# Kernel tuning notes

Measured on AMD Instinct MI355X. Metric: run time of the kernel, lower is better.

Reference implementation:

```python
"""One inference step of a 1-layer hybrid decoder (Hymba-style parallel head groups).

Each layer does the following.
- h = RMSNorm(x). One combined input projection h @ w_in of shape (D_MODEL, 4096) produces the
  HGRN2 group [q | f | i | g] (4 x 512) and the retention group [q | k | v | g] (4 x 512).
- HGRN2 group (4 heads, expand dim 128). f = lb + (1-lb)*sigmoid(W_f h) and k = 1 - f.
  The state update is S_t = diag(f_t) S_{t-1} + k_t i_t^T and the readout is o_t = S_t^T q_t.
  The readout then gets a per-head RMSNorm and a swish output gate.
- Retention group (4 heads, qk dim 128, v dim 128). Rotary positions are applied to q and k.
  Each head has a fixed decay gamma_h = 1 - 2^(-5-h), giving S_t = gamma S_{t-1} + k_t v_t^T
  and o_t = S_t^T q_t. The readout gets a per-head group norm and a swish gate.
- The two groups are concatenated (1024 wide) and passed through one output projection w_out;
  the result is added to the residual.
- h = RMSNorm(x), then up = h @ w_ffn_in of shape (2*D_FF). A causal depthwise conv of width 3
  over positions is applied to up, then u, g = split and the block output is
  (silu(g) * u) @ w_ffn_out, added to the residual.
- A final RMSNorm is applied after the last layer.
Both recurrences are computed chunkwise; within a chunk the decay is exact per token, so every
token reads exactly the state after itself (per-token causal).

Inputs:
  x_prompt (BATCH, SEQ, D_MODEL), positions 0..SEQ-1, starting from zero state.
  x_sample (DEC_BATCH, DEC_SEQ, D_MODEL), positions PAST_LEN..PAST_LEN+DEC_SEQ-1.
  state_hgrn (DEPTH, DEC_BATCH, H_A, DK_A, DV_A)
  state_ret  (DEPTH, DEC_BATCH, H_B, DK_B, DV_B)
  state_conv (DEPTH, DEC_BATCH, CONV_W-1, 2*D_FF): last 2 up-projected rows.
Returns (y_prompt, y_sample, new_hgrn_prompt, new_ret_prompt, new_conv_prompt,
         new_hgrn_sample, new_ret_sample, new_conv_sample):
  y_prompt (BATCH, SEQ, D_MODEL), y_sample (DEC_BATCH, DEC_SEQ, D_MODEL)
  new_hgrn_* (DEPTH, B, H_A, DK_A, DV_A), new_ret_* (DEPTH, B, H_B, DK_B, DV_B),
  new_conv_* (DEPTH, B, CONV_W-1, 2*D_FF), with B = BATCH or DEC_BATCH.
"""
import jax, jax.numpy as jnp
from jax import lax

D_MODEL = 1024
BATCH = 8
SEQ = 2048
DEPTH = 1
DEC_BATCH = 128
DEC_SEQ = 8
PAST_LEN = 16384

MIX_WIDTH = D_MODEL
A_WIDTH = MIX_WIDTH // 2
B_WIDTH = MIX_WIDTH - A_WIDTH
H_A = 4
DK_A = A_WIDTH // H_A
DV_A = A_WIDTH // H_A
H_B = 4
DK_B = B_WIDTH // H_B
DV_B = B_WIDTH // H_B
IN_WIDTH = 4 * A_WIDTH + 4 * B_WIDTH
D_FF = 2816
CONV_W = 3
CHUNK = 64
ROPE_BASE = 10000.0
EPS = 1e-6


F32 = jnp.float32


def _rmsnorm(x, w):
    xf = x.astype(F32)
    return xf * lax.rsqrt(jnp.mean(xf * xf, axis=-1, keepdims=True) + EPS) * w.astype(F32)


def _groupnorm(x, w):
    xf = x.astype(F32)
    mu = jnp.mean(xf, axis=-1, keepdims=True)
    xc = xf - mu
    return xc * lax.rsqrt(jnp.mean(xc * xc, axis=-1, keepdims=True) + EPS) * w.astype(F32)


def _heads(a, h):
    return a.reshape(a.shape[0], a.shape[1], h, -1)


def _rope(x, pos):
    half = x.shape[-1] // 2
    inv = 1.0 / (ROPE_BASE ** (jnp.arange(half, dtype=F32) / half))
    ang = pos.astype(F32)[:, None] * inv[None, :]
    cos = jnp.cos(ang)[None, :, None, :]
    sin = jnp.sin(ang)[None, :, None, :]
    x1, x2 = x[..., :half], x[..., half:]
    return jnp.concatenate([x1 * cos - x2 * sin, x1 * sin + x2 * cos], axis=-1)


def _chunk_len(t):
    return CHUNK if t % CHUNK == 0 else t


def _to_chunks(a, c):
    nb, nt, h, d = a.shape
    return a.reshape(nb, nt // c, c, h, d).transpose(1, 0, 3, 2, 4)


def _from_chunks(a):
    n, nb, h, c, d = a.shape
    return a.transpose(1, 0, 3, 2, 4).reshape(nb, n * c, h, d)


def _hgrn2_chunked(q, k, log_f, v, s0):
    """S_t = diag(f_t) S_{t-1} + k_t v_t^T, o_t = S_t^T q_t. q,k,log_f (B,T,H,DK); v (B,T,H,DV)."""
    c = _chunk_len(q.shape[1])
    mask = jnp.tril(jnp.ones((c, c), dtype=bool))[:, :, None]

    def step(S, inp):
        qq, kk, gg, vv = inp
        b = jnp.cumsum(gg, axis=2)
        rel = b[:, :, :, None, :] - b[:, :, None, :, :]
        dec = jnp.where(mask, jnp.exp(jnp.where(mask, rel, 0.0)), 0.0)
        scores = jnp.einsum('bhtd,bhsd,bhtsd->bhts', qq, kk, dec)
        o = (jnp.einsum('bhts,bhsv->bhtv', scores, vv)
             + jnp.einsum('bhtd,bhdv->bhtv', qq * jnp.exp(b), S))
        b_last = b[:, :, -1:, :]
        S_new = (jnp.exp(b_last[:, :, 0, :])[..., None] * S
                 + jnp.einsum('bhsd,bhsv->bhdv', kk * jnp.exp(b_last - b), vv))
        return S_new, o

    S, o = lax.scan(step, s0, (_to_chunks(q, c), _to_chunks(k, c), _to_chunks(log_f, c), _to_chunks(v, c)))
    return _from_chunks(o), S


def _retention_chunked(q, k, v, s0, log_gamma):
    """S_t = gamma S_{t-1} + k_t v_t^T, o_t = S_t^T q_t, per-head scalar gamma."""
    c = _chunk_len(q.shape[1])
    idx = jnp.arange(c, dtype=F32)
    rel = idx[:, None] - idx[None, :]
    causal = rel >= 0
    lg = log_gamma[:, None, None]
    dec = jnp.where(causal[None], jnp.exp(jnp.where(causal, rel, 0.0)[None] * lg), 0.0)
    inner = jnp.exp((idx + 1.0)[None, :] * log_gamma[:, None])[..., None]
    sdec = jnp.exp((c - 1.0 - idx)[None, :] * log_gamma[:, None])[..., None]
    cdec = jnp.exp(c * log_gamma)[:, None, None]

    def step(S, inp):
        qq, kk, vv = inp
        scores = jnp.einsum('bhtd,bhsd->bhts', qq, kk) * dec
        o = jnp.einsum('bhts,bhsv->bhtv', scores, vv) + jnp.einsum('bhtd,bhdv->bhtv', qq, S) * inner
        S_new = cdec * S + jnp.einsum('bhsd,bhsv->bhdv', kk * sdec, vv)
        return S_new, o

    S, o = lax.scan(step, s0, (_to_chunks(q, c), _to_chunks(k, c), _to_chunks(v, c)))
    return _from_chunks(o), S


def _token_mix(h, pos, s_a, s_b, w_in, lb, norm_a, norm_b, w_out):
    nb, nt, _ = h.shape
    proj = h @ w_in
    A, Bw = A_WIDTH, B_WIDTH
    qa, fa, ia, ga, qb, kb, vb, gb = jnp.split(
        proj, [A, 2 * A, 3 * A, 4 * A, 4 * A + Bw, 4 * A + 2 * Bw, 4 * A + 3 * Bw], axis=-1)
    lbh = lb.reshape(H_A, DK_A)
    f = lbh + (1.0 - lbh) * jax.nn.sigmoid(_heads(fa.astype(F32), H_A))
    oa, s_a_new = _hgrn2_chunked(_heads(qa.astype(F32), H_A), 1.0 - f, jnp.log(f),
                                 _heads(ia.astype(F32), H_A), s_a.astype(F32))
    oa = _rmsnorm(oa, norm_a) * jax.nn.silu(_heads(ga.astype(F32), H_A))
    log_gamma = jnp.log1p(-jnp.exp2(-5.0 - jnp.arange(H_B, dtype=F32)))
    qr = _rope(_heads(qb.astype(F32), H_B), pos)
    kr = _rope(_heads(kb.astype(F32), H_B), pos) * (DK_B ** -0.5)
    ob, s_b_new = _retention_chunked(qr, kr, _heads(vb.astype(F32), H_B), s_b.astype(F32), log_gamma)
    ob = _groupnorm(ob, norm_b) * jax.nn.silu(_heads(gb.astype(F32), H_B))
    o = jnp.concatenate([oa.reshape(nb, nt, A), ob.reshape(nb, nt, Bw)], axis=-1).astype(h.dtype)
    return o @ w_out, s_a_new, s_b_new


def _conv_ffn(h, buf, w_up, conv_w, conv_b, w_down):
    nt = h.shape[1]
    up = h @ w_up
    ext = jnp.concatenate([buf.astype(up.dtype), up], axis=1)
    c = conv_b + sum(ext[:, j:j + nt] * conv_w[j] for j in range(CONV_W))
    u, g = jnp.split(c, 2, axis=-1)
    return (jax.nn.silu(g) * u) @ w_down, ext[:, nt:]


def _trunk(x, pos, s_a, s_b, s_c, w_norm1, w_in, hgrn_lb, hgrn_norm_w, ret_norm_w, w_out,
           w_norm2, w_ffn_in, conv_w, conv_b, w_ffn_out, w_norm_f):
    lb_all = jnp.cumsum(jax.nn.softmax(hgrn_lb.astype(F32), axis=0), axis=0)
    na, nbs, nc = [], [], []
    for l in range(DEPTH):
        h = _rmsnorm(x, w_norm1[l]).astype(x.dtype)
        mix, sa, sb = _token_mix(h, pos, s_a[l], s_b[l], w_in[l], lb_all[l], hgrn_norm_w[l],
                                 ret_norm_w[l], w_out[l])
        x = x + mix
        h = _rmsnorm(x, w_norm2[l]).astype(x.dtype)
        ff, sc = _conv_ffn(h, s_c[l], w_ffn_in[l], conv_w[l], conv_b[l], w_ffn_out[l])
        x = x + ff
        na.append(sa); nbs.append(sb); nc.append(sc)
    y = _rmsnorm(x, w_norm_f).astype(x.dtype)
    return (y, jnp.stack(na).astype(x.dtype), jnp.stack(nbs).astype(x.dtype),
            jnp.stack(nc).astype(x.dtype))


def setup_inputs(seed: int = 0) -> dict:
    key = jax.random.key(seed)
    ks = jax.random.split(key, 20)
    nrm = jax.random.normal
    return {
        "x_prompt": nrm(ks[0], (BATCH, SEQ, D_MODEL), F32),
        "x_sample": nrm(ks[1], (DEC_BATCH, DEC_SEQ, D_MODEL), F32),
        "state_hgrn": 0.3 * nrm(ks[2], (DEPTH, DEC_BATCH, H_A, DK_A, DV_A), F32),
        "state_ret": 0.3 * nrm(ks[3], (DEPTH, DEC_BATCH, H_B, DK_B, DV_B), F32),
        "state_conv": nrm(ks[4], (DEPTH, DEC_BATCH, CONV_W - 1, 2 * D_FF), F32),
        "w_norm1": 1.0 + 0.02 * nrm(ks[5], (DEPTH, D_MODEL), F32),
        "w_in": nrm(ks[6], (DEPTH, D_MODEL, IN_WIDTH), F32) * D_MODEL ** -0.5,
        "hgrn_lb": 0.1 * nrm(ks[7], (DEPTH + 1, A_WIDTH), F32),
        "hgrn_norm_w": 1.0 + 0.02 * nrm(ks[8], (DEPTH, DV_A), F32),
        "ret_norm_w": 1.0 + 0.02 * nrm(ks[9], (DEPTH, DV_B), F32),
        "w_out": nrm(ks[10], (DEPTH, MIX_WIDTH, D_MODEL), F32) * MIX_WIDTH ** -0.5,
        "w_norm2": 1.0 + 0.02 * nrm(ks[11], (DEPTH, D_MODEL), F32),
        "w_ffn_in": nrm(ks[12], (DEPTH, D_MODEL, 2 * D_FF), F32) * D_MODEL ** -0.5,
        "conv_w": nrm(ks[13], (DEPTH, CONV_W, 2 * D_FF), F32) * CONV_W ** -0.5,
        "conv_b": 0.02 * nrm(ks[14], (DEPTH, 2 * D_FF), F32),
        "w_ffn_out": nrm(ks[15], (DEPTH, D_FF, D_MODEL), F32) * D_FF ** -0.5,
        "w_norm_f": 1.0 + 0.02 * nrm(ks[16], (D_MODEL,), F32),
    }


def reference(x_prompt, x_sample, state_hgrn, state_ret, state_conv, w_norm1, w_in, hgrn_lb,
              hgrn_norm_w, ret_norm_w, w_out, w_norm2, w_ffn_in, conv_w, conv_b, w_ffn_out,
              w_norm_f):
    nbp, ntp, _ = x_prompt.shape
    nts = x_sample.shape[1]
    pos_p = jnp.arange(ntp, dtype=jnp.int32)
    pos_s = PAST_LEN + jnp.arange(nts, dtype=jnp.int32)
    z_a = jnp.zeros((DEPTH, nbp, H_A, DK_A, DV_A), F32)
    z_b = jnp.zeros((DEPTH, nbp, H_B, DK_B, DV_B), F32)
    z_c = jnp.zeros((DEPTH, nbp, CONV_W - 1, 2 * D_FF), x_prompt.dtype)
    y_prompt, ha_p, rb_p, cv_p = _trunk(
        x_prompt, pos_p, z_a, z_b, z_c, w_norm1, w_in, hgrn_lb, hgrn_norm_w, ret_norm_w, w_out,
        w_norm2, w_ffn_in, conv_w, conv_b, w_ffn_out, w_norm_f)
    y_sample, ha_s, rb_s, cv_s = _trunk(
        x_sample, pos_s, state_hgrn, state_ret, state_conv, w_norm1, w_in, hgrn_lb, hgrn_norm_w,
        ret_norm_w, w_out, w_norm2, w_ffn_in, conv_w, conv_b, w_ffn_out, w_norm_f)
    return (y_prompt, y_sample, ha_p, rb_p, cv_p, ha_s, rb_s, cv_s)
```

## Files before the change

kernel.hip:

```cpp
#include <hip/hip_runtime.h>
#include <cstdio>
#include <cstdint>
namespace pg8 {
#define PG8_LAS __attribute__((address_space(3)))
typedef unsigned short bf16_t;
typedef short bf16x8 __attribute__((ext_vector_type(8)));
typedef float f32x4 __attribute__((ext_vector_type(4)));
typedef unsigned u32x4 __attribute__((ext_vector_type(4)));
typedef unsigned u32x2 __attribute__((ext_vector_type(2)));
constexpr int BM = 256, BK = 64, HALF = 128, HTB = HALF * BK * 2  , STAGE_BYTES = 8 * HTB, NXCD = 8, WGM = 8;

__host__ __device__ __forceinline__ int lds_byte(int r, int c) { const int st = (r >> 4) * 2 + (c >> 5), rr = r & 15, cc = c & 31, ob = rr * 64 + cc * 2; return st * 1024 + (ob ^ (((ob >> 9) & 1) << 5)); }
__host__ __device__ __forceinline__ void stage_rc(int b, int& R, int& C) { const int st = b / 1024, sb = b % 1024, swz = sb ^ (((sb >> 9) & 1) << 5); R = (st >> 1) * 16 + swz / 64; C = (st & 1) * 32 + (swz % 64) / 2; }
__host__ __device__ __forceinline__ int perm32(int rho) { const int n = rho >> 4, i = rho & 15; return 8 * (i >> 2) + 4 * n + (i & 3); }

struct Unit { int pm, pn; };
struct Gemm { const bf16_t* A; const bf16_t* Bt; int M, N, K; };

struct StaticOrder {
    int nM, nN, nwg, G, c;
    __host__ __device__ void init(int M, int N, int G_, int c_) { nM = M / BM; nN = N / BM; nwg = nM * nN; G = G_; c = c_; }
    __host__ __device__ bool next(int i, Unit& u) const {
        const long L = (long)i * G + c; if (L >= nwg) return false;
        int wgid = (int)L; { const int q = nwg / NXCD, r = nwg % NXCD, xcd = wgid % NXCD, off = wgid / NXCD; wgid = (xcd < r ? xcd * (q + 1) : r * (q + 1) + (xcd - r) * q) + off; }
        const int nig = WGM * nN, gid = wgid / nig, fm = gid * WGM, gsz = (nM - fm) < WGM ? (nM - fm) : WGM;
        u.pm = fm + ((wgid % nig) % gsz); u.pn = (wgid % nig) / gsz; return true;
    }
    __device__ __forceinline__ void a_ready(const Unit&) const {}
    __device__ __forceinline__ void done(const Unit&) const {}
};
typedef __bf16 bf16x2_t __attribute__((ext_vector_type(2)));
typedef float f32x2_t __attribute__((ext_vector_type(2)));
__device__ __forceinline__ unsigned cvt_pk_bf16(float lo, float hi) { const f32x2_t v = {lo, hi}; return __builtin_bit_cast(unsigned, __builtin_convertvector(v, bf16x2_t)); }
constexpr float RMS_EPS = 1e-6f;
struct EpiScaleBf16 {
    static constexpr bool PERM = true, AFTER_DRAIN = false;
    bf16_t* O; int ldc; const float* ss;
    __device__ __forceinline__ void operator()(const f32x4 (&acc)[2][2][4][2], const Unit& u, int wr, int wc, int fr, int fq) const {
        const int row0 = u.pm * BM + wr * 64 + fr, col0 = u.pn * BM + wc * 32 + 8 * fq;
#pragma unroll
        for (int ai = 0; ai < 2; ++ai)
#pragma unroll
            for (int m = 0; m < 4; ++m) { const int row = row0 + ai * HALF + m * 16; const float r = 1.0f / sqrtf(ss[row] * (1.0f / 1024.0f) + RMS_EPS);
                bf16_t* rowp = O + (size_t)row * ldc + col0;
#pragma unroll
                for (int bj = 0; bj < 2; ++bj) { const f32x4 v0 = acc[ai][bj][m][0] * r, v1 = acc[ai][bj][m][1] * r;
                    u32x4 w; w.x = cvt_pk_bf16(v0[0], v0[1]); w.y = cvt_pk_bf16(v0[2], v0[3]); w.z = cvt_pk_bf16(v1[0], v1[1]); w.w = cvt_pk_bf16(v1[2], v1[3]);
                    *(u32x4*)(rowp + bj * HALF) = w; } }
    }
};
struct EpiResF32 {
    static constexpr bool PERM = false, AFTER_DRAIN = false;
    const float* Xp; const float* Xs; float* out; bf16_t* xb; float* ss;
    __device__ __forceinline__ void operator()(const f32x4 (&acc)[2][2][4][2], const Unit& u, int wr, int wc, int fr, int fq) const {
        const int row0 = u.pm * BM + wr * 64 + fr, col0 = u.pn * BM + wc * 32 + 4 * fq;
        const float* X = u.pm < 64 ? Xp : Xs - (size_t)16384 * 1024;
#pragma unroll
        for (int ai = 0; ai < 2; ++ai)
#pragma unroll
            for (int m = 0; m < 4; ++m) { const int row = row0 + ai * HALF + m * 16; const size_t off = (size_t)row * 1024 + col0; float sq = 0.f;
#pragma unroll
                for (int bj = 0; bj < 2; ++bj)
#pragma unroll
                    for (int n = 0; n < 2; ++n) { const f32x4 x = *(const f32x4*)(X + off + bj * HALF + n * 16) + acc[ai][bj][m][n];
                        *(f32x4*)(out + off + bj * HALF + n * 16) = x; sq += (x[0] * x[0] + x[1] * x[1]) + (x[2] * x[2] + x[3] * x[3]);
                        if (xb) { u32x2 w; w.x = cvt_pk_bf16(x[0], x[1]); w.y = cvt_pk_bf16(x[2], x[3]); *(u32x2*)(xb + off + bj * HALF + n * 16) = w; } }
                sq += __shfl_xor(sq, 16); sq += __shfl_xor(sq, 32);
                if (fq == 0) atomicAdd(ss + row, sq); }
    }
};

__device__ __forceinline__ float fexp2(float x) { return __builtin_amdgcn_exp2f(x); }
__device__ __forceinline__ float flog2(float x) { return __builtin_amdgcn_logf(x); }
__device__ __forceinline__ float frcp(float x) { return __builtin_amdgcn_rcpf(x); }
__device__ __forceinline__ float fsigmoid(float x) { return frcp(1.0f + fexp2(-1.4426950408889634f * x)); }
struct EpiPrep {
    static constexpr bool PERM = true, AFTER_DRAIN = false;
    bf16_t* RB; const float* ss; const float* LB; const float* ROPE; float* DVP; float* DVS;
    __device__ __forceinline__ void operator()(const f32x4 (&acc)[2][2][4][2], const Unit& u, int wr, int wc, int fr, int fq) const {
        asm volatile("" : "+v"(fr), "+v"(fq));
        const int kind = u.pn & 1, hp = u.pn >> 1;
        const int row0 = u.pm * BM + wr * 64 + fr, cp = wc * 32 + 8 * fq;
        const bool smp = u.pm >= 64;
        float r[2][4];
#pragma unroll
        for (int ai = 0; ai < 2; ++ai)
#pragma unroll
            for (int m = 0; m < 4; ++m) r[ai][m] = 1.0f / sqrtf(ss[row0 + ai * HALF + m * 16] * (1.0f / 1024.0f) + RMS_EPS);
        bf16_t* base = RB + (size_t)row0 * 4096 + u.pn * BM + cp;
        if (kind == 1) {
#pragma unroll
            for (int ai = 0; ai < 2; ++ai)
#pragma unroll
                for (int m = 0; m < 4; ++m) { bf16_t* rowp = base + (size_t)(ai * HALF + m * 16) * 4096; const float rr = r[ai][m];
                    { const f32x4 v0 = acc[ai][0][m][0] * rr, v1 = acc[ai][0][m][1] * rr;
                      u32x4 w; w.x = cvt_pk_bf16(v0[0], v0[1]); w.y = cvt_pk_bf16(v0[2], v0[3]); w.z = cvt_pk_bf16(v1[0], v1[1]); w.w = cvt_pk_bf16(v1[2], v1[3]); *(u32x4*)rowp = w; }
                    { f32x4 v0 = acc[ai][1][m][0] * rr, v1 = acc[ai][1][m][1] * rr;
#pragma unroll
                      for (int e = 0; e < 4; ++e) { v0[e] = v0[e] * fsigmoid(v0[e]); v1[e] = v1[e] * fsigmoid(v1[e]); }
                      u32x4 w; w.x = cvt_pk_bf16(v0[0], v0[1]); w.y = cvt_pk_bf16(v0[2], v0[3]); w.z = cvt_pk_bf16(v1[0], v1[1]); w.w = cvt_pk_bf16(v1[2], v1[3]); *(u32x4*)(rowp + HALF) = w; } }
        } else if (hp < 4) {
            float lbv[8];
#pragma unroll
            for (int c = 0; c < 8; ++c) lbv[c] = LB[hp * 128 + cp + c];
#pragma unroll
            for (int ai = 0; ai < 2; ++ai) {
                unsigned Qp[4][4], Kp[4][4];
#pragma unroll
                for (int cpair = 0; cpair < 4; ++cpair) {
                    float qo[2][4], ko[2][4];
#pragma unroll
                    for (int cc = 0; cc < 2; ++cc) { const int c = 2 * cpair + cc, n = c >> 2, e = c & 3;
                        float lf[4], kk[4];
#pragma unroll
                        for (int m = 0; m < 4; ++m) { const float fa = acc[ai][1][m][n][e] * r[ai][m]; const float f = lbv[c] + (1.0f - lbv[c]) * fsigmoid(fa); lf[m] = flog2(f); kk[m] = 1.0f - f; }
                        if (!smp) {
#pragma unroll
                            for (int m = 0; m < 4; ++m) {
#pragma unroll
                                for (int d = 1; d < 16; d <<= 1) { const float t = __shfl_up(lf[m], d, 16); if (fr >= d) lf[m] += t; } }
                            float carry = 0.f;
#pragma unroll
                            for (int m = 0; m < 4; ++m) { lf[m] += carry; carry = __shfl(lf[m], 15, 16); }
                            if (fr == 15) DVP[((size_t)((u.pm * 4 + ai * 2 + wr) * 4 + hp)) * 128 + cp + c] = fexp2(lf[3]);
                        } else {
#pragma unroll
                            for (int m = 0; m < 4; ++m) {
#pragma unroll
                                for (int d = 1; d < 8; d <<= 1) { const float t = __shfl_up(lf[m], d, 8); if ((fr & 7) >= d) lf[m] += t; }
                                if ((fr & 7) == 7) { const int seq = (u.pm - 64) * 32 + ai * 16 + wr * 8 + m * 2 + (fr >> 3); DVS[((size_t)(seq * 4 + hp)) * 128 + cp + c] = fexp2(lf[m]); } }
                        }
#pragma unroll
                        for (int m = 0; m < 4; ++m) { const float eb = fexp2(lf[m]); qo[cc][m] = acc[ai][0][m][n][e] * r[ai][m] * eb; ko[cc][m] = kk[m] * frcp(eb); }
                    }
#pragma unroll
                    for (int m = 0; m < 4; ++m) { Qp[m][cpair] = cvt_pk_bf16(qo[0][m], qo[1][m]); Kp[m][cpair] = cvt_pk_bf16(ko[0][m], ko[1][m]); }
                }
#pragma unroll
                for (int m = 0; m < 4; ++m) { bf16_t* rowp = base + (size_t)(ai * HALF + m * 16) * 4096;
                    u32x4 w; w.x = Qp[m][0]; w.y = Qp[m][1]; w.z = Qp[m][2]; w.w = Qp[m][3]; *(u32x4*)rowp = w;
                    u32x4 k; k.x = Kp[m][0]; k.y = Kp[m][1]; k.z = Kp[m][2]; k.w = Kp[m][3]; *(u32x4*)(rowp + HALF) = k; }
            }
        } else {
            const int h = hp - 4; const float lg = flog2(1.0f - fexp2(-5.0f - (float)h));
            const bool isk = wc >= 2; const int j0 = cp & 63;
            bf16_t* obase = RB + (size_t)row0 * 4096 + u.pn * BM + (isk ? 128 : 0) + j0;
#pragma unroll
            for (int ai = 0; ai < 2; ++ai)
#pragma unroll
                for (int m = 0; m < 4; ++m) { const int row = row0 + ai * HALF + m * 16; const int p = smp ? 2048 + (row & 7) : (row & 2047), tau = smp ? (row & 7) : (row & 63);
                    const float dec = fexp2((float)(tau + 1) * lg); const float sc = (isk ? 0.08838834764831845f * frcp(dec) : dec) * r[ai][m];
                    const f32x4* tp = (const f32x4*)(ROPE + ((size_t)p * 64 + j0) * 2); const f32x4 t0 = tp[0], t1 = tp[1], t2 = tp[2], t3 = tp[3];
                    const float cs[8] = {t0[0], t0[2], t1[0], t1[2], t2[0], t2[2], t3[0], t3[2]}, sn[8] = {t0[1], t0[3], t1[1], t1[3], t2[1], t2[3], t3[1], t3[3]};
                    float o1[8], o2[8];
#pragma unroll
                    for (int c = 0; c < 8; ++c) { const float x1 = acc[ai][0][m][c >> 2][c & 3] * sc, x2 = acc[ai][1][m][c >> 2][c & 3] * sc; o1[c] = x1 * cs[c] - x2 * sn[c]; o2[c] = x1 * sn[c] + x2 * cs[c]; }
                    bf16_t* rowp = obase + (size_t)(ai * HALF + m * 16) * 4096;
                    u32x4 w; w.x = cvt_pk_bf16(o1[0], o1[1]); w.y = cvt_pk_bf16(o1[2], o1[3]); w.z = cvt_pk_bf16(o1[4], o1[5]); w.w = cvt_pk_bf16(o1[6], o1[7]); *(u32x4*)rowp = w;
                    u32x4 k; k.x = cvt_pk_bf16(o2[0], o2[1]); k.y = cvt_pk_bf16(o2[2], o2[3]); k.z = cvt_pk_bf16(o2[4], o2[5]); k.w = cvt_pk_bf16(o2[6], o2[7]); *(u32x4*)(rowp + 64) = k; }
        }
    }
};
template <class Epi, class Sched, bool ALIGN_EPI = false, bool SP2 = false>
__device__ __forceinline__ void gemm_phase(PG8_LAS unsigned char* lds, const Gemm g, const Sched& S, const Epi& E) {
    int tid = threadIdx.x; asm volatile("" : "+v"(tid));
    const int wid = __builtin_amdgcn_readfirstlane(tid >> 6), lane = tid & 63, wr = wid >> 2, wc = wid & 3, fr = lane & 15, fq = lane >> 4;
    const int K = g.K, nt = K / BK;
    unsigned voffA[2], voffB[2];
#pragma unroll
    for (int i = 0; i < 2; ++i) { int R, C; stage_rc(tid * 16 + i * 8192, R, C); const int Rb = Epi::PERM ? ((R & ~31) + perm32(R & 31)) : R;
        voffA[i] = (unsigned)(R * K + C) * 2u; voffB[i] = (unsigned)(Rb * K + C) * 2u; }
    const size_t kstep = (size_t)(BK * 2);
    const size_t hstep = (size_t)HALF * K * 2;
    const size_t tstep = 2 * hstep;
    const unsigned ldsw = (unsigned)wid * 1024u;
    const int aoff = lds_byte(wr * 64 + fr, fq * 8), boff = lds_byte(wc * 32 + fr, fq * 8);
#define PG8_SA(b, h) (((b) * 2 + (h)) * HTB)
#define PG8_SB(b, h) ((4 + (b) * 2 + (h)) * HTB)
#define PG8_STAGE(bufoff, gbase, voff) do { _Pragma("unroll") for (int _i = 0; _i < 2; ++_i) \
        __builtin_amdgcn_global_load_lds((const unsigned*)((const char*)(gbase) + (voff)[_i]), (PG8_LAS unsigned*)(lds + (bufoff) + ldsw + _i * 8192), 16, 0, 0); } while (0)
#define PG8_LDA(dst, b, h) do { _Pragma("unroll") for (int m = 0; m < 4; ++m) _Pragma("unroll") for (int k = 0; k < 2; ++k) dst[m][k] = *(const PG8_LAS bf16x8*)(lds + PG8_SA(b, h) + aoff + m * 2048 + k * 1024); } while (0)
#define PG8_LDB(dst, b, h) do { _Pragma("unroll") for (int n = 0; n < 2; ++n) _Pragma("unroll") for (int k = 0; k < 2; ++k) dst[n][k] = *(const PG8_LAS bf16x8*)(lds + PG8_SB(b, h) + boff + n * 2048 + k * 1024); } while (0)
#define PG8_MMA(ai, bj, At, Bt) do { __builtin_amdgcn_s_setprio(1); _Pragma("unroll") for (int m = 0; m < 4; ++m) _Pragma("unroll") for (int n = 0; n < 2; ++n) _Pragma("unroll") for (int k = 0; k < 2; ++k) \
        acc[ai][bj][m][n] = __builtin_amdgcn_mfma_f32_16x16x32_bf16(Bt[n][k], At[m][k], acc[ai][bj][m][n], 0, 0, 0); __builtin_amdgcn_s_setprio(0); } while (0)
#define PG8_WAIT_V(n) asm volatile("s_waitcnt vmcnt(" #n ")" ::: "memory")
#define PG8_WAIT_L(n) asm volatile("s_waitcnt lgkmcnt(" #n ")" ::: "memory")
#define PG8_BAR __builtin_amdgcn_s_barrier()
#define PG8_SCHED __builtin_amdgcn_sched_barrier(0)
    Unit cur, nxt; int ui = 0;
    if (!S.next(0, cur)) return;
    f32x4 acc[2][2][4][2];
#pragma unroll
    for (int a = 0; a < 2; ++a)
#pragma unroll
        for (int b = 0; b < 2; ++b)
#pragma unroll
            for (int m = 0; m < 4; ++m)
#pragma unroll
                for (int n = 0; n < 2; ++n) acc[a][b][m][n] = (f32x4){0.f, 0.f, 0.f, 0.f};
    bf16x8 At[4][2], B0[2][2], B1[2][2];
    const char* cA = (const char*)g.A + (size_t)cur.pm * tstep; const char* cB = (const char*)g.Bt + (size_t)cur.pn * tstep;
    S.a_ready(cur);
    if constexpr (SP2) {
        PG8_STAGE(PG8_SB(0, 0), cB, voffB); PG8_STAGE(PG8_SB(0, 1), cB + hstep, voffB); PG8_STAGE(PG8_SA(0, 0), cA, voffA); PG8_STAGE(PG8_SA(0, 1), cA + hstep, voffA);
        if (wr == 1) PG8_BAR;
        PG8_WAIT_V(2); PG8_BAR;
        PG8_STAGE(PG8_SB(1, 0), cB + kstep, voffB); PG8_STAGE(PG8_SA(1, 0), cA + kstep, voffA); PG8_STAGE(PG8_SB(1, 1), cB + hstep + kstep, voffB);
        PG8_WAIT_V(6); PG8_BAR;
    } else {
        PG8_STAGE(PG8_SB(0, 0), cB, voffB); PG8_STAGE(PG8_SA(0, 0), cA, voffA); PG8_STAGE(PG8_SB(0, 1), cB + hstep, voffB); PG8_STAGE(PG8_SA(0, 1), cA + hstep, voffA);
        if (wr == 1) PG8_BAR;
        PG8_WAIT_V(4); PG8_BAR;
        PG8_STAGE(PG8_SB(1, 0), cB + kstep, voffB); PG8_STAGE(PG8_SA(1, 0), cA + kstep, voffA); PG8_STAGE(PG8_SB(1, 1), cB + hstep + kstep, voffB);
        PG8_WAIT_V(6); PG8_BAR;
    }
    for (;;) {
        const bool has_next = S.next(ui + 1, nxt);
        const char* nA = has_next ? (const char*)g.A + (size_t)nxt.pm * tstep : cA; const char* nB = has_next ? (const char*)g.Bt + (size_t)nxt.pn * tstep : cB;
        for (int t = 0; t < nt; t += 2) {
            const bool last = (t == nt - 2);
            const char* a1 = cA + (size_t)(t + 1) * kstep;
            const char* a2 = last ? nA : cA + (size_t)(t + 2) * kstep; const char* b2 = last ? nB : cB + (size_t)(t + 2) * kstep;
            const char* a3 = a2 + kstep; const char* b3 = b2 + kstep;
            if (last && has_next) S.a_ready(nxt);
            if constexpr (SP2) {
            PG8_LDB(B0, 0, 0); PG8_LDB(B1, 0, 1); PG8_SCHED; PG8_LDA(At, 0, 0); PG8_STAGE(PG8_SA(1, 1), a1 + hstep, voffA);
            PG8_WAIT_V(8); PG8_WAIT_L(0); PG8_BAR; PG8_MMA(0, 0, At, B0); PG8_MMA(0, 1, At, B1); PG8_BAR; PG8_SCHED;
            PG8_LDA(At, 0, 1); PG8_STAGE(PG8_SB(0, 0), b2, voffB); PG8_STAGE(PG8_SB(0, 1), b2 + hstep, voffB); PG8_STAGE(PG8_SA(0, 0), a2, voffA);
            PG8_WAIT_V(8); PG8_WAIT_L(0); PG8_BAR; PG8_MMA(1, 0, At, B0); PG8_MMA(1, 1, At, B1); PG8_BAR; PG8_SCHED;
            PG8_LDB(B0, 1, 0); PG8_LDB(B1, 1, 1); PG8_SCHED; PG8_LDA(At, 1, 0); PG8_STAGE(PG8_SA(0, 1), a2 + hstep, voffA);
            PG8_WAIT_V(8); PG8_WAIT_L(0); PG8_BAR; PG8_MMA(0, 0, At, B0); PG8_MMA(0, 1, At, B1); PG8_BAR; PG8_SCHED;
            PG8_LDA(At, 1, 1); PG8_STAGE(PG8_SB(1, 0), b3, voffB); PG8_STAGE(PG8_SB(1, 1), b3 + hstep, voffB); PG8_STAGE(PG8_SA(1, 0), a3, voffA);
            PG8_WAIT_V(8); PG8_WAIT_L(0); PG8_BAR; PG8_MMA(1, 0, At, B0); PG8_MMA(1, 1, At, B1); PG8_BAR; PG8_SCHED;
            } else {
            PG8_LDB(B0, 0, 0); PG8_SCHED; PG8_LDA(At, 0, 0); PG8_STAGE(PG8_SA(1, 1), a1 + hstep, voffA);
            PG8_WAIT_L(8); PG8_BAR; PG8_WAIT_L(0); PG8_MMA(0, 0, At, B0); PG8_BAR; PG8_SCHED;
            PG8_LDB(B1, 0, 1); PG8_STAGE(PG8_SB(0, 0), b2, voffB);
            PG8_BAR; PG8_WAIT_L(0); PG8_MMA(0, 1, At, B1); PG8_BAR;
            PG8_LDA(At, 0, 1); PG8_STAGE(PG8_SA(0, 0), a2, voffA);
            PG8_BAR; PG8_WAIT_L(0); PG8_MMA(1, 0, At, B0); PG8_BAR; PG8_SCHED;
            PG8_STAGE(PG8_SB(0, 1), b2 + hstep, voffB);
            PG8_WAIT_V(6); PG8_BAR; PG8_MMA(1, 1, At, B1); PG8_BAR;
            PG8_LDB(B0, 1, 0); PG8_SCHED; PG8_LDA(At, 1, 0); PG8_STAGE(PG8_SA(0, 1), a2 + hstep, voffA);
            PG8_WAIT_L(8); PG8_BAR; PG8_WAIT_L(0); PG8_MMA(0, 0, At, B0); PG8_BAR; PG8_SCHED;
            PG8_LDB(B1, 1, 1); PG8_STAGE(PG8_SB(1, 0), b3, voffB);
            PG8_BAR; PG8_WAIT_L(0); PG8_MMA(0, 1, At, B1); PG8_BAR;
            PG8_LDA(At, 1, 1); PG8_STAGE(PG8_SA(1, 0), a3, voffA);
            PG8_BAR; PG8_WAIT_L(0); PG8_MMA(1, 0, At, B0); PG8_BAR; PG8_SCHED;
            PG8_STAGE(PG8_SB(1, 1), b3 + hstep, voffB);
            PG8_WAIT_V(6); PG8_BAR; PG8_MMA(1, 1, At, B1); PG8_BAR;
            }
        }
        if constexpr (ALIGN_EPI) { if (wr == 0) PG8_BAR; }
        if constexpr (!Epi::AFTER_DRAIN) { E(acc, cur, wr, wc, fr, fq); S.done(cur); }
        if (!has_next) break;
#pragma unroll
        for (int a = 0; a < 2; ++a)
#pragma unroll
            for (int b = 0; b < 2; ++b)
#pragma unroll
                for (int m = 0; m < 4; ++m)
#pragma unroll
                    for (int n = 0; n < 2; ++n) acc[a][b][m][n] = (f32x4){0.f, 0.f, 0.f, 0.f};
        cur = nxt; cA = nA; cB = nB; ++ui;
        if constexpr (ALIGN_EPI) { if (wr == 1) PG8_BAR; }
    }
    PG8_WAIT_V(0);
    if constexpr (!ALIGN_EPI) { if (wr == 0) PG8_BAR; }
    PG8_BAR;
    if constexpr (Epi::AFTER_DRAIN) { E.fused(acc, cur, wr, wc, fr, fq, lds, wid, lane); S.done(cur); }
#undef PG8_SA
#undef PG8_SB
#undef PG8_STAGE
#undef PG8_LDA
#undef PG8_LDB
#undef PG8_MMA
#undef PG8_WAIT_V
#undef PG8_WAIT_L
#undef PG8_BAR
#undef PG8_SCHED
}
}
constexpr int NWAVES = 8;
constexpr int D = 1024, MP = 16384, MS = 1024, M = MP + MS;
constexpr int TP = 2048, NBP = 8, TS = 8, NBS = 128, PAST = 16384;
constexpr int INW = 4096, DFF = 2816, UPW = 5632, HD = 128, NH = 4;
constexpr int NHALF = 2, UPH_W = UPW / NHALF;
constexpr size_t MiB = 1u << 20, KiB = 1024;
constexpr size_t WS_CTL = 0, CTL_ZERO_BYTES = 320 * KiB;
constexpr size_t WS_SS2 = 64 * KiB, WS_SS3 = 192 * KiB;
constexpr size_t WS_WIN = 1 * MiB, WS_WOUT = 9 * MiB, WS_WUP = 11 * MiB, WS_WDN = 22 * MiB;
constexpr size_t WS_ROPE = 28 * MiB;
constexpr size_t WS_SS1 = 30 * MiB;
constexpr size_t WS_LB = 30 * MiB + 96 * KiB;
constexpr size_t WS_DVP = 30 * MiB + 128 * KiB;
constexpr size_t WS_DVS = 30 * MiB + 640 * KiB;
constexpr size_t WS_XB = 32 * MiB;
constexpr size_t WS_PROJ = 66 * MiB;
constexpr size_t WS_OHAT = 202 * MiB;
constexpr size_t WS_UPH = 66 * MiB, WS_ACT = 160 * MiB;
constexpr size_t WS_END = 256 * MiB;
static_assert(WS_WDN + (size_t)D * DFF * 2 <= WS_ROPE && WS_ROPE + 2056 * 64 * 8 <= WS_SS1 && WS_SS1 + M * 4 <= WS_XB && WS_XB + (size_t)M * D * 2 <= WS_PROJ, "ws map 1");
static_assert(WS_PROJ + (size_t)M * INW * 2 <= WS_OHAT && WS_OHAT + (size_t)M * D * 2 <= WS_END && WS_UPH + (size_t)M * UPH_W * 2 <= WS_ACT && WS_ACT + (size_t)M * DFF * 2 <= WS_END, "ws map 2");
constexpr int CW_TMO = 0, CW_CODE = 1, CW_BAR = 4096;
constexpr int RING_OFF = 0, RING_BYTES = 131072;
constexpr int LDSCTL_OFF = RING_BYTES, MISC_OFF = LDSCTL_OFF + 320;
constexpr int LDS_BYTES = 147456;
constexpr int RP_OFF = MISC_OFF + 128, RP_STRIDE = 144, RSTAT_OFF = RP_OFF + 64 * RP_STRIDE, RDVEC_OFF = RSTAT_OFF + 1024, R_END = RDVEC_OFF + 1024;
static_assert(RP_OFF % 16 == 0 && R_END <= LDS_BYTES, "LDS map");
#define GAS __attribute__((address_space(1)))
#define LAS __attribute__((address_space(3)))
typedef unsigned short bf16;
typedef unsigned v4u __attribute__((ext_vector_type(4)));
typedef unsigned v2u __attribute__((ext_vector_type(2)));
typedef float f32x4 __attribute__((ext_vector_type(4)));
typedef GAS unsigned gu32;
#define RLX_AGENT __ATOMIC_RELAXED, __HIP_MEMORY_SCOPE_AGENT
#define LDS_WAIT() asm volatile("s_waitcnt lgkmcnt(0)" ::: "memory")
#define VM_WAIT() asm volatile("s_waitcnt vmcnt(0)" ::: "memory")
__device__ __forceinline__ unsigned f2bf(float f) { unsigned u = __builtin_bit_cast(unsigned, f); return (u + 0x7fffu + ((u >> 16) & 1u)) >> 16; }
__device__ __forceinline__ unsigned pk2(float lo, float hi) { return f2bf(lo) | (f2bf(hi) << 16); }
__device__ __forceinline__ float bf2f(unsigned short h) { return __builtin_bit_cast(float, (unsigned)h << 16); }
__device__ __forceinline__ float bflo(unsigned w) { return __builtin_bit_cast(float, w << 16); }
__device__ __forceinline__ float bfhi(unsigned w) { return __builtin_bit_cast(float, w & 0xffff0000u); }

#define XB_TMO      128
#define XB_XCNT(j)  (256  + 64 * (j))
#define XB_XSUB(j)  (1280 + 64 * (j))
#define XB_XGEN(j)  (2304 + 64 * (j))
#define XB_TOP      3328
#define XB_TOPGEN   3392
#define XCD_BAR_WORDS 3456
#define XB_SPIN_CAP (1u << 18)

__device__ __forceinline__ unsigned xb_ld(unsigned* p)              { return __hip_atomic_load(p, __ATOMIC_RELAXED, __HIP_MEMORY_SCOPE_AGENT); }
__device__ __forceinline__ unsigned xb_add(unsigned* p, unsigned v) { return __hip_atomic_fetch_add(p, v, __ATOMIC_RELAXED, __HIP_MEMORY_SCOPE_AGENT); }
__device__ __forceinline__ unsigned xb_xcc_id() { return (unsigned)__builtin_amdgcn_s_getreg((3 << 11) | 20) & 0xFu; }
#define XB_SPIN(cond, bar) do { unsigned _sp = 0; while (cond) { __builtin_amdgcn_s_sleep(1); \
    if ((++_sp & 255u) == 0u) { if (xb_ld(&(bar)[XB_TMO])) break; if (_sp > XB_SPIN_CAP) { atomicAdd(&(bar)[XB_TMO], 1u); break; } } } } while (0)

struct XcdBarrier {
    unsigned* bar; unsigned x;
    volatile LAS unsigned* st;
};

__device__ __forceinline__ XcdBarrier xcd_barrier_post(unsigned* bar, volatile LAS unsigned* st) {
    XcdBarrier b; b.bar = bar; b.x = xb_xcc_id(); b.st = st;
    if (threadIdx.x == 0) (void)xb_add(&bar[XB_XCNT(b.x)], 1u);
    return b;
}
__device__ __forceinline__ void xcd_barrier_complete(unsigned* bar, unsigned x, unsigned& nloc, unsigned& nx) {
    const unsigned G = gridDim.x * gridDim.y * gridDim.z;
    unsigned sum, cnt, mine, sp = 0u;
    for (;;) {
        sum = 0u; cnt = 0u; mine = 0u;
#pragma unroll
        for (unsigned j = 0; j < 16; ++j) { const unsigned c = xb_ld(&bar[XB_XCNT(j)]); sum += c; cnt += (c > 0u) ? 1u : 0u; mine = (j == x) ? c : mine; }
        if (sum == G) break;
        __builtin_amdgcn_s_sleep(1);
        if ((++sp & 255u) == 0u) { if (xb_ld(&bar[XB_TMO])) break; if (sp > XB_SPIN_CAP) { atomicAdd(&bar[XB_TMO], 1u); break; } }
    }
    nloc = mine > 0u ? mine : 1u; nx = cnt > 0u ? cnt : 1u;
}

__device__ __forceinline__ void xcd_barrier(const XcdBarrier& b) {
    asm volatile("s_waitcnt vmcnt(0)" ::: "memory");
    __syncthreads();
    if (threadIdx.x == 0) {
        unsigned* bar = b.bar;
        __builtin_amdgcn_s_waitcnt(0);
        unsigned nloc = b.st[0], nx = b.st[1];
        if (nloc == 0u) { xcd_barrier_complete(bar, b.x, nloc, nx); b.st[0] = nloc; b.st[1] = nx; }
        const unsigned old = xb_add(&bar[XB_XSUB(b.x)], 1u);
        const unsigned gen = old / nloc;
        if (old + 1u == (gen + 1u) * nloc) {
            __builtin_amdgcn_fence(__ATOMIC_RELEASE, "agent");
            asm volatile("s_waitcnt vmcnt(0)" ::: "memory");
            const unsigned og = xb_add(&bar[XB_TOP], 1u);
            const unsigned tg = og / nx;
            if (og + 1u == (tg + 1u) * nx) xb_add(&bar[XB_TOPGEN], 1u);
            else XB_SPIN(xb_ld(&bar[XB_TOPGEN]) == tg, bar);
            __builtin_amdgcn_fence(__ATOMIC_ACQUIRE, "agent");
            xb_add(&bar[XB_XGEN(b.x)], 1u);
            asm volatile("s_waitcnt vmcnt(0)" ::: "memory");
        } else {
            XB_SPIN(xb_ld(&bar[XB_XGEN(b.x)]) == gen, bar);
            __builtin_amdgcn_fence(__ATOMIC_ACQUIRE, "agent");
            asm volatile("s_waitcnt vmcnt(0)" ::: "memory");
        }
    }
    __syncthreads();
}
#ifndef PH_MASK
#define PH_MASK 127
#endif
__device__ __forceinline__ float wave_sum(float v) {
#pragma unroll
    for (int o = 1; o < 64; o <<= 1) v += __shfl_xor(v, o);
    return v;
}
__device__ __forceinline__ float silu_f(float x) { return x / (1.0f + expf(-x)); }
__device__ __forceinline__ void sincos_acc(double ang, float& c, float& s) {
    const double TWO_OVER_PI = 0.63661977236758134308, PIO2_HI = 1.57079632679489655800e+00, PIO2_LO = 6.12323399573676603587e-17;
    const double q = rint(ang * TWO_OVER_PI);
    double r = fma(-q, PIO2_HI, ang); r = fma(-q, PIO2_LO, r);
    const int n = ((int)q) & 3;
    const double z = r * r;
    const double S1 = -1.66666666666666324348e-01, S2 = 8.33333333332248946124e-03, S3 = -1.98412698298579493134e-04, S4 = 2.75573137070700676789e-06, S5 = -2.50507602534068634195e-08, S6 = 1.58969099521155010221e-10;
    const double C1 = 4.16666666666666019037e-02, C2 = -1.38888888888741095749e-03, C3 = 2.48015872894767294178e-05, C4 = -2.75573143513906633035e-07, C5 = 2.08757232129817482790e-09, C6 = -1.13596475577881948265e-11;
    const double sn = r + r * z * (S1 + z * (S2 + z * (S3 + z * (S4 + z * (S5 + z * S6)))));
    const double cs = 1.0 - 0.5 * z + z * z * (C1 + z * (C2 + z * (C3 + z * (C4 + z * (C5 + z * C6)))));
    double sv, cv;
    if (n == 0) { sv = sn; cv = cs; } else if (n == 1) { sv = cs; cv = -sn; } else if (n == 2) { sv = -sn; cv = -cs; } else { sv = -cs; cv = sn; }
    c = (float)cv; s = (float)sv;
}
__device__ __forceinline__ int up_col_map(int n) { const int g = n >= DFF ? 1 : 0, ch = n - g * DFF; return (ch >> 7) * 256 + g * 128 + (ch & 127); }
__device__ __forceinline__ int in_col_map(int n) {
    const int grp = n >> 11, part = (n >> 9) & 3, h = (n >> 7) & 3, c = n & 127, hp = grp * 4 + h;
    if (part >= 2) return (2 * hp + 1) * 256 + (part - 2) * 128 + c;
    if (grp == 0) return (2 * hp) * 256 + part * 128 + c;
    return (2 * hp) * 256 + (c >> 6) * 128 + part * 64 + (c & 63);
}
template <int MAPMODE>
__device__ __forceinline__ void p0_transpose_item(const float* W, int K, int N, bf16* WT, const float* kscale, LAS float* scr, int item, int lane) {
    const int nblk = N / 32, kb = item / nblk, nb = item % nblk, k0 = 64 * kb, n0 = 32 * nb;
#pragma unroll 8
    for (int i = 0; i < 32; ++i) { const int kk = 2 * i + (lane >> 5); const float sc = kscale ? kscale[k0 + kk] : 1.0f; scr[kk * 33 + (lane & 31)] = W[(size_t)(k0 + kk) * N + n0 + (lane & 31)] * sc; }
    LDS_WAIT(); asm volatile("" ::: "memory");
    const int c = lane & 7;
    const int r0 = MAPMODE == 1 ? up_col_map(n0) : MAPMODE == 2 ? in_col_map(n0) : n0;
#pragma unroll
    for (int j = 0; j < 4; ++j) { const int n = (lane >> 3) + 8 * j; const LAS float* s = scr + (8 * c) * 33 + n;
        v4u o; o.x = pk2(s[0 * 33], s[1 * 33]); o.y = pk2(s[2 * 33], s[3 * 33]); o.z = pk2(s[4 * 33], s[5 * 33]); o.w = pk2(s[6 * 33], s[7 * 33]);
        *(GAS v4u*)(WT + (size_t)(r0 + n) * K + k0 + 8 * c) = o; }
    LDS_WAIT(); asm volatile("" ::: "memory");
}
__device__ __forceinline__ void x_row_to_bf16(const float* xrow, bf16* orow, float* ss, int lane) {
    const GAS f32x4* xr = (const GAS f32x4*)xrow + lane;
    f32x4 v[4]; float s = 0.f;
#pragma unroll
    for (int j = 0; j < 4; ++j) { v[j] = xr[64 * j]; s += (v[j].x * v[j].x + v[j].y * v[j].y) + (v[j].z * v[j].z + v[j].w * v[j].w); }
    s = wave_sum(s);
    if (lane == 0) *ss = s;
    GAS unsigned long long* o8 = (GAS unsigned long long*)orow + lane;
#pragma unroll
    for (int j = 0; j < 4; ++j) o8[64 * j] = (unsigned long long)pk2(v[j].x, v[j].y) | ((unsigned long long)pk2(v[j].z, v[j].w) << 32);
}

typedef short bf16x8 __attribute__((ext_vector_type(8)));
typedef short s16x4 __attribute__((ext_vector_type(4)));
template <int CTRL> __device__ __forceinline__ float dppf(float x) { return __builtin_bit_cast(float, __builtin_amdgcn_update_dpp(0, __builtin_bit_cast(int, x), CTRL, 0xf, 0xf, true)); }
__device__ __forceinline__ float row16_sum(float x) { x += dppf<0xB1>(x); x += dppf<0x4E>(x); x += dppf<0x141>(x); x += dppf<0x140>(x); return x; }
__device__ __forceinline__ unsigned off_b(unsigned row, unsigned ch) { return 256u * row + 16u * (ch ^ (((row & 3) << 2) | ((row >> 2) & 3))); }
__device__ __forceinline__ unsigned row_read_addr_16(unsigned lane, unsigned rb, unsigned s) { return off_b((lane & 15) + 16 * rb, 4 * s + (lane >> 4)); }
__device__ __forceinline__ unsigned tr_read_addr_16(unsigned lane, unsigned c, unsigned ks, unsigned t) {
    const unsigned g = lane >> 4, q = (lane & 15) >> 2, p = lane & 3; return off_b(32 * ks + 8 * g + 4 * t + q, 2 * c + (p >> 1)) + 8 * (p & 1); }
__device__ __forceinline__ s16x4 lds_tr(LAS unsigned char* p) { return __builtin_amdgcn_ds_read_tr16_b64_v4i16((LAS s16x4*)p); }
__device__ __forceinline__ bf16x8 cat8(s16x4 a, s16x4 b) { bf16x8 r; r[0] = a[0]; r[1] = a[1]; r[2] = a[2]; r[3] = a[3]; r[4] = b[0]; r[5] = b[1]; r[6] = b[2]; r[7] = b[3]; return r; }
__device__ __forceinline__ bf16x8 pack8(f32x4 a, f32x4 b) { v4u w; w.x = pg8::cvt_pk_bf16(a[0], a[1]); w.y = pg8::cvt_pk_bf16(a[2], a[3]); w.z = pg8::cvt_pk_bf16(b[0], b[1]); w.w = pg8::cvt_pk_bf16(b[2], b[3]); return __builtin_bit_cast(bf16x8, w); }
#define RBAR() do { asm volatile("s_waitcnt lgkmcnt(0)" ::: "memory"); __builtin_amdgcn_s_barrier(); asm volatile("" ::: "memory"); } while (0)

template <bool RET>
__device__ __forceinline__ void rec_chain(LAS unsigned char* lds, const bf16* RB, const float* DVP, const float* normw, float* s_out, bf16* OHAT, int b, int h) {
    int tid = threadIdx.x; asm volatile("" : "+v"(tid));
    const int w = __builtin_amdgcn_readfirstlane(tid >> 6), l = tid & 63, g = l >> 4, c16 = l & 15;
    const int hp = (RET ? 4 : 0) + h, row_base = b * TP;
    const float dconst = RET ? exp2f(64.0f * log2f(1.0f - exp2f(-5.0f - (float)h))) : 1.0f;
    const float nw = normw[16 * w + c16];
    const bf16* gsrc = RB + (size_t)(row_base + (tid >> 6)) * INW + hp * 512 + (tid & 63) * 8;
    v4u pf[8]; f32x4 pfd = {0.f, 0.f, 0.f, 0.f};
#define REC_LOAD(c) do { _Pragma("unroll") for (int i_ = 0; i_ < 8; ++i_) pf[i_] = *(const v4u*)(gsrc + (size_t)((c) * 64 + 8 * i_) * INW); \
        if (!RET && tid < 32) pfd = *(const f32x4*)(DVP + ((size_t)((b * 32 + (c)) * 4 + h)) * 128 + tid * 4); } while (0)
#define REC_STORE(buf) do { _Pragma("unroll") for (int i_ = 0; i_ < 8; ++i_) *(LAS v4u*)(lds + (buf) * 65536 + ((tid & 63) >> 4) * 16384 + off_b((tid >> 6) + 8 * i_, tid & 15)) = pf[i_]; \
        if (!RET && tid < 32) *(LAS f32x4*)(lds + RDVEC_OFF + (buf) * 512 + tid * 16) = pfd; } while (0)
#define REC_PTILE(buf, ti, si) do { f32x4 a_ = {0.f, 0.f, 0.f, 0.f}; \
        _Pragma("unroll") for (int ks_ = 0; ks_ < 4; ++ks_) { const bf16x8 ak_ = *(const LAS bf16x8*)(lds + (buf) * 65536 + 16384 + row_read_addr_16(l, (si), ks_)); \
            const bf16x8 bq_ = *(const LAS bf16x8*)(lds + (buf) * 65536 + row_read_addr_16(l, (ti), ks_)); a_ = __builtin_amdgcn_mfma_f32_16x16x32_bf16(ak_, bq_, a_, 0, 0, 0); } \
        if ((si) == (ti)) { _Pragma("unroll") for (int r_ = 0; r_ < 4; ++r_) a_[r_] = (4 * g + r_ <= c16) ? a_[r_] : 0.f; } \
        v2u pw_; pw_.x = pg8::cvt_pk_bf16(a_[0], a_[1]); pw_.y = pg8::cvt_pk_bf16(a_[2], a_[3]); \
        *(LAS v2u*)(lds + RP_OFF + (16 * (ti) + c16) * RP_STRIDE + (16 * (si) + 4 * g) * 2) = pw_; } while (0)
#define REC_PHASE1(buf) do { switch (w) { case 0: REC_PTILE(buf, 0, 0); REC_PTILE(buf, 3, 2); break; case 1: REC_PTILE(buf, 1, 0); REC_PTILE(buf, 3, 3); break; case 2: REC_PTILE(buf, 1, 1); break; \
        case 3: REC_PTILE(buf, 2, 0); break; case 4: REC_PTILE(buf, 2, 1); break; case 5: REC_PTILE(buf, 2, 2); break; case 6: REC_PTILE(buf, 3, 0); break; default: REC_PTILE(buf, 3, 1); break; } } while (0)
    f32x4 S[8];
#pragma unroll
    for (int i = 0; i < 8; ++i) S[i] = (f32x4){0.f, 0.f, 0.f, 0.f};
    if (tid < 256) { const int t = tid >> 2, q4 = tid & 3; const int ti = t >> 4; if (ti == 0 || ti == 2) *(LAS v2u*)(lds + RP_OFF + t * RP_STRIDE + (16 * (ti + 1) + 4 * q4) * 2) = (v2u){0u, 0u}; }
    if (tid < 256) *(LAS float*)(lds + RSTAT_OFF + tid * 4) = 0.f;
    REC_LOAD(0); REC_STORE(0);
    RBAR();
    REC_LOAD(1);
    REC_PHASE1(0);
    for (int c = 0; c < 32; ++c) {
        const int buf = c & 1;
        LAS unsigned char* tb = lds + buf * 65536;
        RBAR();
        bf16x8 bv[2];
#pragma unroll
        for (int ks = 0; ks < 2; ++ks) bv[ks] = cat8(lds_tr(tb + 32768 + tr_read_addr_16(l, w, ks, 0)), lds_tr(tb + 32768 + tr_read_addr_16(l, w, ks, 1)));
        f32x4 O[4];
#pragma unroll
        for (int ti = 0; ti < 4; ++ti) O[ti] = (f32x4){0.f, 0.f, 0.f, 0.f};
#pragma unroll
        for (int k4 = 0; k4 < 4; ++k4) {
            const bf16x8 bs = pack8(S[2 * k4], S[2 * k4 + 1]);
#pragma unroll
            for (int ti = 0; ti < 4; ++ti) {
                const s16x4 lo = *(const LAS s16x4*)(tb + off_b(16 * ti + c16, 4 * k4 + (g >> 1)) + 8 * (g & 1)), hi = *(const LAS s16x4*)(tb + off_b(16 * ti + c16, 4 * k4 + 2 + (g >> 1)) + 8 * (g & 1));
                O[ti] = __builtin_amdgcn_mfma_f32_16x16x32_bf16(cat8(lo, hi), bs, O[ti], 0, 0, 0); }
        }
#pragma unroll
        for (int ti = 0; ti < 4; ++ti)
#pragma unroll
            for (int ks = 0; ks < 2; ++ks) if (ks <= (ti >> 1)) {
                const bf16x8 ap = *(const LAS bf16x8*)(lds + RP_OFF + (16 * ti + c16) * RP_STRIDE + (32 * ks + 8 * g) * 2);
                O[ti] = __builtin_amdgcn_mfma_f32_16x16x32_bf16(ap, bv[ks], O[ti], 0, 0, 0); }
#pragma unroll
        for (int i = 0; i < 8; ++i) {
#pragma unroll
            for (int ks = 0; ks < 2; ++ks) { const bf16x8 ak = cat8(lds_tr(tb + 16384 + tr_read_addr_16(l, i, ks, 0)), lds_tr(tb + 16384 + tr_read_addr_16(l, i, ks, 1)));
                S[i] = __builtin_amdgcn_mfma_f32_16x16x32_bf16(ak, bv[ks], S[i], 0, 0, 0); }
            if (RET) S[i] = S[i] * dconst; else S[i] = S[i] * *(const LAS f32x4*)(lds + RDVEC_OFF + buf * 512 + (16 * i + 4 * g) * 4);
            if (i & 1) __builtin_amdgcn_sched_barrier(0);
        }
        LAS float* st = (LAS float*)(lds + RSTAT_OFF + buf * 512);
#pragma unroll
        for (int ti = 0; ti < 4; ++ti)
#pragma unroll
            for (int r = 0; r < 4; ++r) { const float o = O[ti][r]; const float s2 = row16_sum(o * o); float s1 = 0.f; if (RET) s1 = row16_sum(o);
                if (c16 == 0) { if (RET) __hip_atomic_fetch_add(st + 16 * ti + 4 * g + r, s1, __ATOMIC_RELAXED, __HIP_MEMORY_SCOPE_WORKGROUP);
                                __hip_atomic_fetch_add(st + 64 + 16 * ti + 4 * g + r, s2, __ATOMIC_RELAXED, __HIP_MEMORY_SCOPE_WORKGROUP); } }
        if (c + 1 < 32) REC_STORE(buf ^ 1);
        RBAR();
#pragma unroll
        for (int ti = 0; ti < 4; ++ti) {
            const f32x4 m1 = *(const LAS f32x4*)(lds + RSTAT_OFF + buf * 512 + (16 * ti + 4 * g) * 4), m2 = *(const LAS f32x4*)(lds + RSTAT_OFF + buf * 512 + 256 + (16 * ti + 4 * g) * 4);
            const s16x4 gs = lds_tr(tb + 49152 + off_b(16 * ti + 4 * g + (c16 >> 2), 2 * w + ((c16 & 3) >> 1)) + 8 * (c16 & 1));
#pragma unroll
            for (int r = 0; r < 4; ++r) {
                float val;
                if (RET) { const float mu = m1[r] * (1.0f / HD); const float var = fmaxf(m2[r] * (1.0f / HD) - mu * mu, 0.f); val = (O[ti][r] - mu) * (1.0f / sqrtf(var + 1e-6f)); }
                else val = O[ti][r] * (1.0f / sqrtf(m2[r] * (1.0f / HD) + 1e-6f));
                OHAT[(size_t)(row_base + c * 64 + 16 * ti + 4 * g + r) * D + hp * HD + 16 * w + c16] = (bf16)f2bf(val * nw * bf2f((unsigned short)gs[r])); }
        }
        if (tid < 128) *(LAS float*)(lds + RSTAT_OFF + (buf ^ 1) * 512 + tid * 4) = 0.f;
        if (c + 2 < 32) REC_LOAD(c + 2);
        if (c + 1 < 32) REC_PHASE1(buf ^ 1);
    }
#pragma unroll
    for (int i = 0; i < 8; ++i)
#pragma unroll
        for (int r = 0; r < 4; ++r) s_out[(size_t)(16 * i + 4 * g + r) * HD + 16 * w + c16] = S[i][r];
    RBAR();
#undef REC_LOAD
#undef REC_STORE
#undef REC_PTILE
#undef REC_PHASE1
}

__device__ __forceinline__ float group_sum128(float v, LAS float* red, int d) {
#pragma unroll
    for (int o = 32; o > 0; o >>= 1) v += __shfl_xor(v, o);
    __syncthreads();
    if ((d & 63) == 0) red[d >> 6] = v;
    __syncthreads();
    return red[0] + red[1];
}
template <bool RET>
__device__ __forceinline__ void rec_item(LAS float* scr, const bf16* RB, const float* DVS, const float* normw, const float* s_in, float* s_out, bf16* ohat, int seq, int h, int kh, int d) {
    LAS float* sq = scr; LAS float* sk = scr + 128; LAS float* po = scr + 384; LAS float* red = scr + 640 + 2 * kh;
    float S[64];
    { const float* p = s_in + (size_t)(kh * 64) * HD + d;
#pragma unroll
      for (int k8 = 0; k8 < 8; ++k8) {
#pragma unroll
          for (int j = 0; j < 8; ++j) S[8 * k8 + j] = p[j * HD];
          p += 8 * HD; asm volatile("" : "+v"(p)); } }
    const int hp = (RET ? 4 : 0) + h, row0 = MP + seq * TS;
    const float nw = normw[d];
    for (int t = 0; t < TS; ++t) {
        const bf16* pr = RB + (size_t)(row0 + t) * INW + hp * 512;
        const float qv = bf2f(pr[d]), kv = bf2f(pr[128 + d]), v = bf2f(pr[256 + d]), gs = bf2f(pr[384 + d]);
        __syncthreads();
        if (kh == 0) { sq[d] = qv; sk[d] = kv; }
        __syncthreads();
        float o = 0.f;
#pragma unroll
        for (int k = 0; k < 64; ++k) { S[k] = fmaf(sk[kh * 64 + k], v, S[k]); o = fmaf(S[k], sq[kh * 64 + k], o); }
        po[kh * 128 + d] = o;
        __syncthreads();
        o = po[d] + po[128 + d];
        float res;
        if (!RET) { const float ss = group_sum128(o * o, red, d); res = o * (1.0f / sqrtf(ss * (1.0f / HD) + 1e-6f)); }
        else { const float mu = group_sum128(o, red, d) * (1.0f / HD); const float xc = o - mu; const float var = group_sum128(xc * xc, red, d) * (1.0f / HD); res = xc * (1.0f / sqrtf(var + 1e-6f)); }
        if (kh == 0) ohat[(size_t)(row0 + t) * D + hp * HD + d] = (bf16)f2bf(res * nw * gs);
    }
    const float dconst = RET ? exp2f(8.0f * log2f(1.0f - exp2f(-5.0f - (float)h))) : 1.0f;
    __syncthreads();
    if (!RET && kh == 0) sq[d] = DVS[((size_t)(seq * 4 + h)) * 128 + d];
    __syncthreads();
    { float* p = s_out + (size_t)(kh * 64) * HD + d;
#pragma unroll
      for (int k8 = 0; k8 < 8; ++k8) {
#pragma unroll
          for (int j = 0; j < 8; ++j) { const float dd = RET ? dconst : sq[kh * 64 + 8 * k8 + j]; p[j * HD] = S[8 * k8 + j] * dd; }
          p += 8 * HD; asm volatile("" : "+v"(p)); } }
}

struct Args { const float* in[17]; float* out; unsigned char* ws; };
__global__ void __launch_bounds__(NWAVES * 64, 2) hyb_fwd(Args args) {
    extern __shared__ __attribute__((aligned(16))) unsigned char lds_raw[];
    LAS unsigned char* lds = (LAS unsigned char*)lds_raw;
    volatile LAS unsigned* MISC = (volatile LAS unsigned*)(lds + MISC_OFF);
    const int tid = threadIdx.x, lane = tid & 63, wave = __builtin_amdgcn_readfirstlane(tid >> 6);
    const int G = gridDim.x; const int bx = blockIdx.x; const int vcu = (G % 8 == 0) ? (bx % 8) * (G / 8) + bx / 8 : bx;
    unsigned char* ws = args.ws;
    gu32* ctl = (gu32*)(ws + WS_CTL);
    const float* x_prompt = args.in[0]; const float* x_sample = args.in[1]; const float* state_hgrn = args.in[2]; const float* state_ret = args.in[3]; const float* state_conv = args.in[4];
    const float* w_norm1 = args.in[5]; const float* w_in = args.in[6]; const float* hgrn_lb = args.in[7]; const float* hgrn_norm_w = args.in[8]; const float* ret_norm_w = args.in[9];
    const float* w_out = args.in[10]; const float* w_norm2 = args.in[11]; const float* w_ffn_in = args.in[12]; const float* conv_w = args.in[13]; const float* conv_b = args.in[14];
    const float* w_ffn_out = args.in[15]; const float* w_norm_f = args.in[16];
    float* out_y = args.out;
    float* out_hgp = out_y + (size_t)M * D; float* out_rtp = out_hgp + (size_t)NBP * NH * HD * HD; float* out_cvp = out_rtp + (size_t)NBP * NH * HD * HD;
    float* out_hgs = out_cvp + (size_t)NBP * 2 * UPW; float* out_rts = out_hgs + (size_t)NBS * NH * HD * HD; float* out_cvs = out_rts + (size_t)NBS * NH * HD * HD;
    bf16* WIN = (bf16*)(ws + WS_WIN); bf16* WOUT = (bf16*)(ws + WS_WOUT); bf16* WUP = (bf16*)(ws + WS_WUP); bf16* WDN = (bf16*)(ws + WS_WDN);
    float2* ROPE = (float2*)(ws + WS_ROPE); float* LBT = (float*)(ws + WS_LB); float* DVP = (float*)(ws + WS_DVP); float* DVS = (float*)(ws + WS_DVS); float* SS1 = (float*)(ws + WS_SS1); float* SS2 = (float*)(ws + WS_SS2); float* SS3 = (float*)(ws + WS_SS3);
    bf16* XB = (bf16*)(ws + WS_XB); bf16* PROJ = (bf16*)(ws + WS_PROJ); bf16* OHAT = (bf16*)(ws + WS_OHAT); bf16* UPH = (bf16*)(ws + WS_UPH); bf16* ACT = (bf16*)(ws + WS_ACT);

    for (int u = tid; u < (LDS_BYTES - LDSCTL_OFF) / 4; u += NWAVES * 64) ((LAS unsigned*)(lds + LDSCTL_OFF))[u] = 0u;
    __syncthreads();
    XcdBarrier bar = xcd_barrier_post((unsigned*)(ctl + CW_BAR), MISC + 8);
    const int gw = vcu * NWAVES + wave, NGW = G * NWAVES;

#if PH_MASK & 1
    {
        LAS float* scr = (LAS float*)(lds + RING_OFF + wave * 16384);
        constexpr int I_IN = (D / 64) * (INW / 32), I_OUT = (D / 64) * (D / 32), I_UP = (D / 64) * (UPW / 32), I_DN = (DFF / 64) * (D / 32);
        constexpr int NITEMS = I_IN + I_OUT + I_UP + I_DN;
        for (int it = gw; it < NITEMS; it += NGW) {
            int r = it;
            if (r < I_IN) { p0_transpose_item<2>(w_in, D, INW, WIN, w_norm1, scr, r, lane); continue; } r -= I_IN;
            if (r < I_OUT) { p0_transpose_item<0>(w_out, D, D, WOUT, nullptr, scr, r, lane); continue; } r -= I_OUT;
            if (r < I_UP) { p0_transpose_item<1>(w_ffn_in, D, UPW, WUP, w_norm2, scr, r, lane); continue; } r -= I_UP;
            p0_transpose_item<0>(w_ffn_out, DFF, D, WDN, nullptr, scr, r, lane);
        }
        for (int m = gw; m < M; m += NGW) x_row_to_bf16(m < MP ? x_prompt + (size_t)m * D : x_sample + (size_t)(m - MP) * D, XB + (size_t)m * D, SS1 + m, lane);
        if (bx == 0) { const float a0 = hgrn_lb[tid], a1 = hgrn_lb[512 + tid]; const float mx = fmaxf(a0, a1), e0 = expf(a0 - mx), e1 = expf(a1 - mx); LBT[tid] = e0 / (e0 + e1); }
        for (int i = vcu * 512 + tid; i < 2056 * 64; i += G * 512) {
            const int p = i >> 6, j = i & 63; const int pos = p < 2048 ? p : PAST + (p - 2048);
            const double inv = exp2(-(double)j * (13.287712379549449 / 64.0));
            float c, s; sincos_acc((double)pos * inv, c, s); ROPE[i] = make_float2(c, s);
        }
    }
    xcd_barrier(bar);

#endif
#if PH_MASK & 2
    {
        pg8::Gemm g{XB, WIN, M, INW, D}; pg8::StaticOrder S; S.init(M, INW, G, bx);
        pg8::EpiPrep E{PROJ, SS1, LBT, (const float*)ROPE, DVP, DVS};
        pg8::gemm_phase<pg8::EpiPrep, pg8::StaticOrder, true, true>(lds + RING_OFF, g, S, E);
    }
    xcd_barrier(bar);

#endif
#if PH_MASK & 4
    {
        if (bx < 64) {
            const int b = (bx >> 2) & 7, h = bx & 3;
            if (bx < 32) rec_chain<false>(lds, PROJ, DVP, hgrn_norm_w, out_hgp + (size_t)(b * 4 + h) * HD * HD, OHAT, b, h);
            else rec_chain<true>(lds, PROJ, DVP, ret_norm_w, out_rtp + (size_t)(b * 4 + h) * HD * HD, OHAT, b, h);
        } else {
            int t2 = threadIdx.x; asm volatile("" : "+v"(t2));
            const int grp = t2 >> 8, kh = (t2 >> 7) & 1, d = t2 & 127;
            LAS float* scr = (LAS float*)(lds + RING_OFF) + grp * 1024;
            for (int q = bx - 64; q < 512; q += G - 64) {
                if (q < 256) { const int it = q * 2 + grp, seq = it >> 2, h = it & 3;
                    rec_item<false>(scr, PROJ, DVS, hgrn_norm_w, state_hgrn + (size_t)it * HD * HD, out_hgs + (size_t)it * HD * HD, OHAT, seq, h, kh, d); }
                else { const int it = (q - 256) * 2 + grp, seq = it >> 2, h = it & 3;
                    rec_item<true>(scr, PROJ, DVS, ret_norm_w, state_ret + (size_t)it * HD * HD, out_rts + (size_t)it * HD * HD, OHAT, seq, h, kh, d); }
            }
        }
    }
    xcd_barrier(bar);

#endif
#if PH_MASK & 8
    {
        pg8::Gemm g{OHAT, WOUT, M, D, D}; pg8::StaticOrder S; S.init(M, D, G, bx);
        pg8::EpiResF32 E{x_prompt, x_sample, out_y, XB, SS2};
        pg8::gemm_phase<pg8::EpiResF32, pg8::StaticOrder, true, true>(lds + RING_OFF, g, S, E);
    }
    xcd_barrier(bar);

#endif
#if PH_MASK & 16
    for (int half = 0; half < NHALF; ++half) {
        {
            pg8::Gemm g{XB, WUP + (size_t)half * UPH_W * D, M, UPH_W, D}; pg8::StaticOrder S; S.init(M, UPH_W, G, bx);
            pg8::EpiScaleBf16 E{UPH, UPH_W, SS2};
            pg8::gemm_phase<pg8::EpiScaleBf16, pg8::StaticOrder, true, true>(lds + RING_OFF, g, S, E);
        }
        xcd_barrier(bar);
        for (int i = vcu * 512 + tid; i < M * 176; i += G * 512) {
            const int row = i / 176, g8 = i - row * 176, pnl = g8 >> 4, c8 = (g8 & 15) * 8, ch = (half * 11 + pnl) * 128 + c8;
            const bool smp = row >= MP; const int rr = smp ? row - MP : row, T = smp ? TS : TP, b = smp ? rr >> 3 : rr >> 11, t = rr & (T - 1);
            float cu[8], cg[8];
#pragma unroll
            for (int e = 0; e < 8; ++e) { cu[e] = conv_b[ch + e]; cg[e] = conv_b[DFF + ch + e]; }
#pragma unroll
            for (int j = 0; j < 3; ++j) {
                const int tt = t - 2 + j; float eu[8], eg[8];
                if (tt >= 0) { const bf16* p = UPH + (size_t)(row - 2 + j) * UPH_W + pnl * 256 + c8; const v4u a = *(const v4u*)p, bb = *(const v4u*)(p + 128);
#pragma unroll
                    for (int e = 0; e < 4; ++e) { eu[2 * e] = bflo(a[e]); eu[2 * e + 1] = bfhi(a[e]); eg[2 * e] = bflo(bb[e]); eg[2 * e + 1] = bfhi(bb[e]); } }
                else if (smp) { const float* p = state_conv + (size_t)(b * 2 + tt + 2) * UPW + ch;
#pragma unroll
                    for (int e = 0; e < 8; ++e) { eu[e] = p[e]; eg[e] = p[DFF + e]; } }
                else {
#pragma unroll
                    for (int e = 0; e < 8; ++e) { eu[e] = 0.f; eg[e] = 0.f; } }
#pragma unroll
                for (int e = 0; e < 8; ++e) { cu[e] = fmaf(conv_w[j * UPW + ch + e], eu[e], cu[e]); cg[e] = fmaf(conv_w[j * UPW + DFF + ch + e], eg[e], cg[e]); }
                if (j == 2 && t >= T - 2) { float* cs = (smp ? out_cvs : out_cvp) + (size_t)(b * 2 + (t - (T - 2))) * UPW + ch;
#pragma unroll
                    for (int e = 0; e < 8; ++e) { cs[e] = eu[e]; cs[DFF + e] = eg[e]; } }
            }
            v4u o;
#pragma unroll
            for (int e = 0; e < 4; ++e) o[e] = pk2(silu_f(cg[2 * e]) * cu[2 * e], silu_f(cg[2 * e + 1]) * cu[2 * e + 1]);
            *(v4u*)(ACT + (size_t)row * DFF + ch) = o;
        }
        xcd_barrier(bar);
    }

#endif
#if PH_MASK & 32
    {
        pg8::Gemm g{ACT, WDN, M, D, DFF}; pg8::StaticOrder S; S.init(M, D, G, bx);
        pg8::EpiResF32 E{out_y, out_y + (size_t)MP * D, out_y, nullptr, SS3};
        pg8::gemm_phase<pg8::EpiResF32, pg8::StaticOrder, true, true>(lds + RING_OFF, g, S, E);
    }
    xcd_barrier(bar);

#endif
#if PH_MASK & 64
    for (int m = gw; m < M; m += NGW) {
        const float r = 1.0f / sqrtf(SS3[m] * (1.0f / D) + 1e-6f);
        GAS f32x4* xr = (GAS f32x4*)(out_y + (size_t)m * D) + lane; const GAS f32x4* wf = (const GAS f32x4*)w_norm_f + lane;
#pragma unroll
        for (int j = 0; j < 4; ++j) { const f32x4 v = xr[64 * j], w = wf[64 * j]; xr[64 * j] = v * r * w; }
    }
#endif
}

extern "C" void kernel_launch(void* const* d_in, const int* in_sizes, int n_in, void* d_out, int out_size, void* d_ws, size_t ws_size, hipStream_t stream) {
    static int grid = 0;
    if (grid == 0) {
        if (n_in != 17 || ws_size < WS_END) { fprintf(stderr, "kernel_launch: unexpected inputs (n_in %d, ws %zu); nothing launched\n", n_in, ws_size); grid = -1; return; }
        int dev = 0, cus = 0, per_cu = 0;
        if (hipGetDevice(&dev) != hipSuccess || hipDeviceGetAttribute(&cus, hipDeviceAttributeMultiprocessorCount, dev) != hipSuccess) { grid = -1; return; }
        if (hipFuncSetAttribute((const void*)hyb_fwd, hipFuncAttributeMaxDynamicSharedMemorySize, LDS_BYTES) != hipSuccess) { fprintf(stderr, "kernel_launch: hipFuncSetAttribute failed\n"); grid = -1; return; }
        if (hipOccupancyMaxActiveBlocksPerMultiprocessor(&per_cu, (const void*)hyb_fwd, NWAVES * 64, LDS_BYTES) != hipSuccess || per_cu < 1)
            fprintf(stderr, "kernel_launch: note: occupancy query reports %d workgroups per CU\n", per_cu);
        (void)hipGetLastError();
        grid = cus;
    }
    if (grid < 0) return;
    if (hipMemsetAsync((char*)d_ws + WS_CTL, 0, CTL_ZERO_BYTES, stream) != hipSuccess) return;
    Args a{};
    for (int i = 0; i < 17; ++i) a.in[i] = (const float*)d_in[i];
    a.out = (float*)d_out; a.ws = (unsigned char*)d_ws;
    hipLaunchKernelGGL(hyb_fwd, dim3(grid), dim3(NWAVES * 64), LDS_BYTES, stream, a);
}
```

Measured before the change: 1.077 ms.

## Rewrite recurrence phase as unified MFMA chunk core with blocked OHAT layout

Replaces the scalar per-token decode recurrence (rec_item) with the same MFMA chunked core used for prompts. Sample sequences run as single 8-token chunks with state loaded from global memory. The core is restructured to triple-buffer q/k tiles and double-buffer v, P and stats in an enlarged LDS map. It also writes OHAT in a 16-row blocked layout, which the output-projection GEMM reads through a new ABLK addressing mode for its A operand. Debug repeat and ablation macros are added but off by default. The risks are more LDS use, wasted compute on zero-padded sample tiles, and layout coupling between the two phases.

New measurement: 1.018 ms. -5.5%, faster.

```diff
diff --git a/kernel.hip b/kernel.hip
--- a/kernel.hip
+++ b/kernel.hip
@@ -161,7 +161,7 @@
         }
     }
 };
-template <class Epi, class Sched, bool ALIGN_EPI = false, bool SP2 = false>
+template <class Epi, class Sched, bool ALIGN_EPI = false, bool SP2 = false, bool ABLK = false>
 __device__ __forceinline__ void gemm_phase(PG8_LAS unsigned char* lds, const Gemm g, const Sched& S, const Epi& E) {
     int tid = threadIdx.x; asm volatile("" : "+v"(tid));
     const int wid = __builtin_amdgcn_readfirstlane(tid >> 6), lane = tid & 63, wr = wid >> 2, wc = wid & 3, fr = lane & 15, fq = lane >> 4;
@@ -169,8 +169,8 @@
     unsigned voffA[2], voffB[2];
 #pragma unroll
     for (int i = 0; i < 2; ++i) { int R, C; stage_rc(tid * 16 + i * 8192, R, C); const int Rb = Epi::PERM ? ((R & ~31) + perm32(R & 31)) : R;
-        voffA[i] = (unsigned)(R * K + C) * 2u; voffB[i] = (unsigned)(Rb * K + C) * 2u; }
-    const size_t kstep = (size_t)(BK * 2);
+        voffA[i] = ABLK ? (unsigned)(((R >> 4) * (K >> 3) + (C >> 3)) * 256 + (R & 15) * 16) : (unsigned)(R * K + C) * 2u; voffB[i] = (unsigned)(Rb * K + C) * 2u; }
+    const size_t kstep = (size_t)(BK * 2), kstepA = ABLK ? (size_t)(BK / 8) * 256 : kstep;
     const size_t hstep = (size_t)HALF * K * 2;
     const size_t tstep = 2 * hstep;
     const unsigned ldsw = (unsigned)wid * 1024u;
@@ -205,13 +205,13 @@
         PG8_STAGE(PG8_SB(0, 0), cB, voffB); PG8_STAGE(PG8_SB(0, 1), cB + hstep, voffB); PG8_STAGE(PG8_SA(0, 0), cA, voffA); PG8_STAGE(PG8_SA(0, 1), cA + hstep, voffA);
         if (wr == 1) PG8_BAR;
         PG8_WAIT_V(2); PG8_BAR;
-        PG8_STAGE(PG8_SB(1, 0), cB + kstep, voffB); PG8_STAGE(PG8_SA(1, 0), cA + kstep, voffA); PG8_STAGE(PG8_SB(1, 1), cB + hstep + kstep, voffB);
+        PG8_STAGE(PG8_SB(1, 0), cB + kstep, voffB); PG8_STAGE(PG8_SA(1, 0), cA + kstepA, voffA); PG8_STAGE(PG8_SB(1, 1), cB + hstep + kstep, voffB);
         PG8_WAIT_V(6); PG8_BAR;
     } else {
         PG8_STAGE(PG8_SB(0, 0), cB, voffB); PG8_STAGE(PG8_SA(0, 0), cA, voffA); PG8_STAGE(PG8_SB(0, 1), cB + hstep, voffB); PG8_STAGE(PG8_SA(0, 1), cA + hstep, voffA);
         if (wr == 1) PG8_BAR;
         PG8_WAIT_V(4); PG8_BAR;
-        PG8_STAGE(PG8_SB(1, 0), cB + kstep, voffB); PG8_STAGE(PG8_SA(1, 0), cA + kstep, voffA); PG8_STAGE(PG8_SB(1, 1), cB + hstep + kstep, voffB);
+        PG8_STAGE(PG8_SB(1, 0), cB + kstep, voffB); PG8_STAGE(PG8_SA(1, 0), cA + kstepA, voffA); PG8_STAGE(PG8_SB(1, 1), cB + hstep + kstep, voffB);
         PG8_WAIT_V(6); PG8_BAR;
     }
     for (;;) {
@@ -219,9 +219,9 @@
         const char* nA = has_next ? (const char*)g.A + (size_t)nxt.pm * tstep : cA; const char* nB = has_next ? (const char*)g.Bt + (size_t)nxt.pn * tstep : cB;
         for (int t = 0; t < nt; t += 2) {
             const bool last = (t == nt - 2);
-            const char* a1 = cA + (size_t)(t + 1) * kstep;
-            const char* a2 = last ? nA : cA + (size_t)(t + 2) * kstep; const char* b2 = last ? nB : cB + (size_t)(t + 2) * kstep;
-            const char* a3 = a2 + kstep; const char* b3 = b2 + kstep;
+            const char* a1 = cA + (size_t)(t + 1) * kstepA;
+            const char* a2 = last ? nA : cA + (size_t)(t + 2) * kstepA; const char* b2 = last ? nB : cB + (size_t)(t + 2) * kstep;
+            const char* a3 = a2 + kstepA; const char* b3 = b2 + kstep;
             if (last && has_next) S.a_ready(nxt);
             if constexpr (SP2) {
             PG8_LDB(B0, 0, 0); PG8_LDB(B1, 0, 1); PG8_SCHED; PG8_LDA(At, 0, 0); PG8_STAGE(PG8_SA(1, 1), a1 + hstep, voffA);
@@ -305,8 +305,8 @@
 constexpr int CW_TMO = 0, CW_CODE = 1, CW_BAR = 4096;
 constexpr int RING_OFF = 0, RING_BYTES = 131072;
 constexpr int LDSCTL_OFF = RING_BYTES, MISC_OFF = LDSCTL_OFF + 320;
-constexpr int LDS_BYTES = 147456;
-constexpr int RP_OFF = MISC_OFF + 128, RP_STRIDE = 144, RSTAT_OFF = RP_OFF + 64 * RP_STRIDE, RDVEC_OFF = RSTAT_OFF + 1024, R_END = RDVEC_OFF + 1024;
+constexpr int LDS_BYTES = 163840;
+constexpr int RQK_OFF = 0, RV_OFF = 98304, RP_OFF = MISC_OFF + 128, RP_STRIDE = 144, RP_BYTES = 64 * RP_STRIDE, RSTAT_OFF = RP_OFF + 2 * RP_BYTES, RSTAT_BYTES = 4096, RDVEC_OFF = RSTAT_OFF + 2 * RSTAT_BYTES, R_END = RDVEC_OFF + 1536;
 static_assert(RP_OFF % 16 == 0 && R_END <= LDS_BYTES, "LDS map");
 #define GAS __attribute__((address_space(1)))
 #define LAS __attribute__((address_space(3)))
@@ -394,6 +394,16 @@
 #ifndef PH_MASK
 #define PH_MASK 127
 #endif
+#ifndef REP_MASK
+#define REP_MASK 0
+#endif
+#define REPS(k) ((((REP_MASK) >> (k)) & 1) + 1)
+#ifndef REP_ABL
+#define REP_ABL 0
+#endif
+#ifndef REP_SEL
+#define REP_SEL 3
+#endif
 __device__ __forceinline__ float wave_sum(float v) {
 #pragma unroll
     for (int o = 1; o < 64; o <<= 1) v += __shfl_xor(v, o);
@@ -451,7 +461,7 @@
 typedef short s16x4 __attribute__((ext_vector_type(4)));
 template <int CTRL> __device__ __forceinline__ float dppf(float x) { return __builtin_bit_cast(float, __builtin_amdgcn_update_dpp(0, __builtin_bit_cast(int, x), CTRL, 0xf, 0xf, true)); }
 __device__ __forceinline__ float row16_sum(float x) { x += dppf<0xB1>(x); x += dppf<0x4E>(x); x += dppf<0x141>(x); x += dppf<0x140>(x); return x; }
-__device__ __forceinline__ unsigned off_b(unsigned row, unsigned ch) { return 256u * row + 16u * (ch ^ (((row & 3) << 2) | ((row >> 2) & 3))); }
+__device__ __forceinline__ unsigned off_b(unsigned row, unsigned ch) { return 2048u * (row >> 3) + 512u * (ch >> 2) + 64u * (row & 7) + 16u * ((ch & 3) ^ ((row >> 2) & 3)); }
 __device__ __forceinline__ unsigned row_read_addr_16(unsigned lane, unsigned rb, unsigned s) { return off_b((lane & 15) + 16 * rb, 4 * s + (lane >> 4)); }
 __device__ __forceinline__ unsigned tr_read_addr_16(unsigned lane, unsigned c, unsigned ks, unsigned t) {
     const unsigned g = lane >> 4, q = (lane & 15) >> 2, p = lane & 3; return off_b(32 * ks + 8 * g + 4 * t + q, 2 * c + (p >> 1)) + 8 * (p & 1); }
@@ -460,150 +470,160 @@
 __device__ __forceinline__ bf16x8 pack8(f32x4 a, f32x4 b) { v4u w; w.x = pg8::cvt_pk_bf16(a[0], a[1]); w.y = pg8::cvt_pk_bf16(a[2], a[3]); w.z = pg8::cvt_pk_bf16(b[0], b[1]); w.w = pg8::cvt_pk_bf16(b[2], b[3]); return __builtin_bit_cast(bf16x8, w); }
 #define RBAR() do { asm volatile("s_waitcnt lgkmcnt(0)" ::: "memory"); __builtin_amdgcn_s_barrier(); asm volatile("" ::: "memory"); } while (0)
 
-template <bool RET>
-__device__ __forceinline__ void rec_chain(LAS unsigned char* lds, const bf16* RB, const float* DVP, const float* normw, float* s_out, bf16* OHAT, int b, int h) {
+template <bool RET, bool SMP, int ABL = 0>
+__device__ __forceinline__ void rec_core(LAS unsigned char* lds, const bf16* RB, const float* DV, const float* normw, const float* s_in, float* s_out, bf16* OHAT, bf16* dummy, int h, int first, int stride, int count) {
+    constexpr int NT = SMP ? 1 : 4, NKS = SMP ? 1 : 2, NQK = SMP ? 1 : 4, NV = SMP ? 1 : 2;
     int tid = threadIdx.x; asm volatile("" : "+v"(tid));
     const int w = __builtin_amdgcn_readfirstlane(tid >> 6), l = tid & 63, g = l >> 4, c16 = l & 15;
-    const int hp = (RET ? 4 : 0) + h, row_base = b * TP;
-    const float dconst = RET ? exp2f(64.0f * log2f(1.0f - exp2f(-5.0f - (float)h))) : 1.0f;
-    const float nw = normw[16 * w + c16];
-    const bf16* gsrc = RB + (size_t)(row_base + (tid >> 6)) * INW + hp * 512 + (tid & 63) * 8;
-    v4u pf[8]; f32x4 pfd = {0.f, 0.f, 0.f, 0.f};
-#define REC_LOAD(c) do { _Pragma("unroll") for (int i_ = 0; i_ < 8; ++i_) pf[i_] = *(const v4u*)(gsrc + (size_t)((c) * 64 + 8 * i_) * INW); \
-        if (!RET && tid < 32) pfd = *(const f32x4*)(DVP + ((size_t)((b * 32 + (c)) * 4 + h)) * 128 + tid * 4); } while (0)
-#define REC_STORE(buf) do { _Pragma("unroll") for (int i_ = 0; i_ < 8; ++i_) *(LAS v4u*)(lds + (buf) * 65536 + ((tid & 63) >> 4) * 16384 + off_b((tid >> 6) + 8 * i_, tid & 15)) = pf[i_]; \
-        if (!RET && tid < 32) *(LAS f32x4*)(lds + RDVEC_OFF + (buf) * 512 + tid * 16) = pfd; } while (0)
-#define REC_PTILE(buf, ti, si) do { f32x4 a_ = {0.f, 0.f, 0.f, 0.f}; \
-        _Pragma("unroll") for (int ks_ = 0; ks_ < 4; ++ks_) { const bf16x8 ak_ = *(const LAS bf16x8*)(lds + (buf) * 65536 + 16384 + row_read_addr_16(l, (si), ks_)); \
-            const bf16x8 bq_ = *(const LAS bf16x8*)(lds + (buf) * 65536 + row_read_addr_16(l, (ti), ks_)); a_ = __builtin_amdgcn_mfma_f32_16x16x32_bf16(ak_, bq_, a_, 0, 0, 0); } \
+    const int hp = (RET ? 4 : 0) + h;
+    const float dconst = RET ? exp2f((SMP ? 8.0f : 64.0f) * log2f(1.0f - exp2f(-5.0f - (float)h))) : 1.0f;
+    const f32x4 nw = *(const f32x4*)(normw + 16 * w + 4 * g);
+    const unsigned q_ = c16 >> 2, p_l = c16 & 3, p1_ = p_l >> 1;
+    unsigned KB[2][2], VB[2], QB[2];
+#pragma unroll
+    for (int t = 0; t < 2; ++t) {
+#pragma unroll
+        for (int ib = 0; ib < 2; ++ib) KB[t][ib] = 2048u * g + 64u * q_ + 8u * (p_l & 1) + 256u * t + 32u * (ib ^ (g & 1)) + 16u * (p1_ ^ t);
+        VB[t] = 2048u * g + 64u * q_ + 8u * (p_l & 1) + 256u * t + 32u * ((w & 1) ^ (g & 1)) + 16u * (p1_ ^ t) + 512u * (w >> 1);
+    }
+    const unsigned RR = 2048u * (c16 >> 3) + 64u * (c16 & 7) + 16u * (g ^ ((c16 >> 2) & 3));
+#pragma unroll
+    for (int e = 0; e < 2; ++e) QB[e] = 2048u * (c16 >> 3) + 64u * (c16 & 7) + 16u * ((2 * e + (g >> 1)) ^ ((c16 >> 2) & 3)) + 8u * (g & 1);
+    const unsigned WQ = 2048u * (tid >> 8) + 512u * ((tid & 15) >> 2) + 64u * ((tid >> 5) & 7) + 16u * ((tid & 3) ^ ((tid >> 7) & 3)) + 16384u * ((tid & 31) >> 4);
+    const unsigned WV = 2048u * (tid >> 7) + 512u * ((tid & 15) >> 2) + 64u * ((tid >> 4) & 7) + 16u * ((tid & 3) ^ ((tid >> 6) & 3));
+    const unsigned PW = RP_STRIDE * c16 + 8u * g, PR = RP_STRIDE * c16 + 16u * g;
+#define REC_ROW0(c) (SMP ? MP + (((first) + (c) * (stride)) >> 2) * TS : (first) * TP + (c) * 64)
+#define REC_HEAD(c) (SMP ? (((first) + (c) * (stride)) & 3) : h)
+    v4u pq[NQK], pv[NV]; v2u pg[NT]; f32x4 pfd = {0.f, 0.f, 0.f, 0.f};
+    const bool ldq = SMP ? tid < 256 : true, ldv = SMP ? tid < 128 : true;
+    const unsigned qoff = ((unsigned)(SMP ? (tid >> 5) & 7 : tid >> 5) * INW + (tid & 31) * 8) * 2u, voff = ((unsigned)(SMP ? (tid >> 4) & 7 : tid >> 4) * INW + 256 + (tid & 15) * 8) * 2u;
+    const unsigned goff = ((unsigned)(SMP ? (c16 & 7) : c16) * INW + 384 + 16 * w + 4 * g) * 2u, ooff = (unsigned)(2 * w + (g >> 1)) * 256u + (unsigned)c16 * 16u + (g & 1) * 8u;
+#define REC_UB(c) ((const char*)RB + ((size_t)REC_ROW0(c) * INW + (RET ? 2048 : 0) + REC_HEAD(c) * 512) * 2)
+#define REC_LOADQK(c) do { { const char* ub_ = REC_UB(c); \
+        _Pragma("unroll") for (int i_ = 0; i_ < NQK; ++i_) pq[i_] = *(const v4u*)(ub_ + (size_t)i_ * (16 * INW * 2) + qoff); } \
+        if (!RET) pfd = *(const f32x4*)(DV + (SMP ? (size_t)((first) + (c) * (stride)) : (size_t)(((first) * 32 + (c)) * 4 + h)) * 128 + (tid & 31) * 4); } while (0)
+#define REC_STOREQK(c) do { if (ldq) { _Pragma("unroll") for (int i_ = 0; i_ < NQK; ++i_) *(LAS v4u*)(lds + RQK_OFF + ((c) % 3) * 32768 + WQ + 4096 * i_) = pq[i_]; } \
+        if (!RET && tid < 32) *(LAS f32x4*)(lds + RDVEC_OFF + ((c) % 3) * 512 + tid * 16) = pfd; } while (0)
+#define REC_LOADV(c) do { { const char* ub_ = REC_UB(c); \
+        _Pragma("unroll") for (int i_ = 0; i_ < NV; ++i_) pv[i_] = *(const v4u*)(ub_ + (size_t)i_ * (32 * INW * 2) + voff); } } while (0)
+#define REC_STOREV(c) do { if (ldv) { _Pragma("unroll") for (int i_ = 0; i_ < NV; ++i_) *(LAS v4u*)(lds + RV_OFF + ((c) & 1) * 16384 + WV + 8192 * i_) = pv[i_]; } } while (0)
+#define REC_LOADG(c) do { const char* ub_ = REC_UB(c); \
+        _Pragma("unroll") for (int ti_ = 0; ti_ < NT; ++ti_) pg[ti_] = *(const v2u*)(ub_ + (size_t)ti_ * (16 * INW * 2) + goff); } while (0)
+#define REC_PTILE(slot, pb, ti, si) do { f32x4 a_ = {0.f, 0.f, 0.f, 0.f}; \
+        _Pragma("unroll") for (int ks_ = 0; ks_ < 4; ++ks_) { const bf16x8 ak_ = *(const LAS bf16x8*)(lds + RQK_OFF + (slot) * 32768 + 16384 + RR + 4096 * (si) + 512 * ks_); \
+            const bf16x8 bq_ = *(const LAS bf16x8*)(lds + RQK_OFF + (slot) * 32768 + RR + 4096 * (ti) + 512 * ks_); a_ = __builtin_amdgcn_mfma_f32_16x16x32_bf16(ak_, bq_, a_, 0, 0, 0); } \
         if ((si) == (ti)) { _Pragma("unroll") for (int r_ = 0; r_ < 4; ++r_) a_[r_] = (4 * g + r_ <= c16) ? a_[r_] : 0.f; } \
         v2u pw_; pw_.x = pg8::cvt_pk_bf16(a_[0], a_[1]); pw_.y = pg8::cvt_pk_bf16(a_[2], a_[3]); \
-        *(LAS v2u*)(lds + RP_OFF + (16 * (ti) + c16) * RP_STRIDE + (16 * (si) + 4 * g) * 2) = pw_; } while (0)
-#define REC_PHASE1(buf) do { switch (w) { case 0: REC_PTILE(buf, 0, 0); REC_PTILE(buf, 3, 2); break; case 1: REC_PTILE(buf, 1, 0); REC_PTILE(buf, 3, 3); break; case 2: REC_PTILE(buf, 1, 1); break; \
-        case 3: REC_PTILE(buf, 2, 0); break; case 4: REC_PTILE(buf, 2, 1); break; case 5: REC_PTILE(buf, 2, 2); break; case 6: REC_PTILE(buf, 3, 0); break; default: REC_PTILE(buf, 3, 1); break; } } while (0)
-    f32x4 S[8];
-#pragma unroll
-    for (int i = 0; i < 8; ++i) S[i] = (f32x4){0.f, 0.f, 0.f, 0.f};
-    if (tid < 256) { const int t = tid >> 2, q4 = tid & 3; const int ti = t >> 4; if (ti == 0 || ti == 2) *(LAS v2u*)(lds + RP_OFF + t * RP_STRIDE + (16 * (ti + 1) + 4 * q4) * 2) = (v2u){0u, 0u}; }
-    if (tid < 256) *(LAS float*)(lds + RSTAT_OFF + tid * 4) = 0.f;
-    REC_LOAD(0); REC_STORE(0);
+        *(LAS v2u*)(lds + RP_OFF + (pb) * RP_BYTES + PW + 2304 * (ti) + 32 * (si)) = pw_; } while (0)
+#define REC_PHASE1(slot, pb) do { if (SMP) { if (w == 0) REC_PTILE(slot, pb, 0, 0); } else { switch (w) { case 0: REC_PTILE(slot, pb, 0, 0); REC_PTILE(slot, pb, 3, 2); break; case 1: REC_PTILE(slot, pb, 1, 0); REC_PTILE(slot, pb, 3, 3); break; \
+        case 2: REC_PTILE(slot, pb, 1, 1); break; case 3: REC_PTILE(slot, pb, 2, 0); break; case 4: REC_PTILE(slot, pb, 2, 1); break; case 5: REC_PTILE(slot, pb, 2, 2); break; case 6: REC_PTILE(slot, pb, 3, 0); break; default: REC_PTILE(slot, pb, 3, 1); break; } } } while (0)
+    f32x4 S[8], Sn[8];
+    if (tid < 256) { const int t = tid >> 2, q4 = tid & 3; const int ti = t >> 4; if (ti == 0 || ti == 2) { *(LAS v2u*)(lds + RP_OFF + t * RP_STRIDE + (16 * (ti + 1) + 4 * q4) * 2) = (v2u){0u, 0u}; *(LAS v2u*)(lds + RP_OFF + RP_BYTES + t * RP_STRIDE + (16 * (ti + 1) + 4 * q4) * 2) = (v2u){0u, 0u}; } }
+    if (SMP) { for (int q = tid; q < 8 * 24 * 16; q += 512) { const int slot = q / (24 * 16), rr = 8 + (q / 16) % 24, ch = q & 15;
+            const int base = slot < 6 ? RQK_OFF + (slot >> 1) * 32768 + (slot & 1) * 16384 : RV_OFF + (slot - 6) * 16384; *(LAS v4u*)(lds + base + off_b(rr, ch)) = (v4u){0u, 0u, 0u, 0u}; } }
+    if (!SMP) {
+#pragma unroll
+        for (int i = 0; i < 8; ++i) S[i] = (f32x4){0.f, 0.f, 0.f, 0.f};
+    }
+#define REC_LOADS(dst, c) do { const float* p_ = s_in + (size_t)((first) + (c) * (stride)) * HD * HD + (size_t)(4 * g) * HD + 16 * w + c16; \
+        _Pragma("unroll") for (int i_ = 0; i_ < 8; ++i_) { _Pragma("unroll") for (int r_ = 0; r_ < 4; ++r_) dst[i_][r_] = p_[(16 * i_ + r_) * HD]; } } while (0)
+    const int last = count - 1; const bool never = count > (1 << 20);
+#define ABL_ON(bit) (!(ABL & (bit)) || never)
+    REC_LOADQK(0); REC_LOADV(0); REC_STOREQK(0); REC_STOREV(0);
+    { const int c1 = last < 1 ? last : 1; REC_LOADQK(c1); REC_STOREQK(1); }
+    if (SMP) REC_LOADS(S, 0);
     RBAR();
-    REC_LOAD(1);
-    REC_PHASE1(0);
-    for (int c = 0; c < 32; ++c) {
-        const int buf = c & 1;
-        LAS unsigned char* tb = lds + buf * 65536;
+    REC_PHASE1(0, 0);
+    RBAR();
+#pragma clang loop unroll(disable)
+    for (int c = 0; c < count; ++c) {
+        const int c1 = c + 1 < count ? c + 1 : last, c2 = c + 2 < count ? c + 2 : last;
+        if (ABL_ON(4)) { REC_LOADQK(c2); REC_LOADV(c1); REC_LOADG(c); }
+        if (SMP) REC_LOADS(Sn, c1);
+        LAS unsigned char* qb = lds + RQK_OFF + (c % 3) * 32768; LAS unsigned char* vb = lds + RV_OFF + (c & 1) * 16384; LAS unsigned char* pb = lds + RP_OFF + (c & 1) * RP_BYTES;
+        const float dcur = (RET && SMP) ? exp2f(8.0f * log2f(1.0f - exp2f(-5.0f - (float)REC_HEAD(c)))) : dconst;
+        bf16x8 bv[NKS];
+#pragma unroll
+        for (int ks = 0; ks < NKS; ++ks) bv[ks] = cat8(lds_tr(vb + VB[0] + 8192 * ks), lds_tr(vb + VB[1] + 8192 * ks));
+        f32x4 O[NT];
+#pragma unroll
+        for (int ti = 0; ti < NT; ++ti) O[ti] = (f32x4){0.f, 0.f, 0.f, 0.f};
+        if (ABL_ON(16))
+#pragma unroll
+        for (int k4 = 0; k4 < 4; ++k4) {
+            const bf16x8 as = pack8(S[2 * k4], S[2 * k4 + 1]);
+#pragma unroll
+            for (int ti = 0; ti < NT; ++ti) {
+                const s16x4 lo = *(const LAS s16x4*)(qb + QB[0] + 4096 * ti + 512 * k4), hi = *(const LAS s16x4*)(qb + QB[1] + 4096 * ti + 512 * k4);
+                O[ti] = __builtin_amdgcn_mfma_f32_16x16x32_bf16(as, cat8(lo, hi), O[ti], 0, 0, 0); }
+        }
+#pragma unroll
+        for (int ti = 0; ti < NT; ++ti)
+#pragma unroll
+            for (int ks = 0; ks < NKS; ++ks) if (ks <= (ti >> 1)) {
+                const bf16x8 bp = *(const LAS bf16x8*)(pb + PR + 2304 * ti + 64 * ks);
+                O[ti] = __builtin_amdgcn_mfma_f32_16x16x32_bf16(bv[ks], bp, O[ti], 0, 0, 0); }
+        if (ABL_ON(8))
+#pragma unroll
+        for (int i = 0; i < 8; ++i) {
+#pragma unroll
+            for (int ks = 0; ks < NKS; ++ks) { const bf16x8 ak = cat8(lds_tr(qb + 16384 + KB[0][i & 1] + 8192 * ks + 512 * (i >> 1)), lds_tr(qb + 16384 + KB[1][i & 1] + 8192 * ks + 512 * (i >> 1)));
+                S[i] = __builtin_amdgcn_mfma_f32_16x16x32_bf16(ak, bv[ks], S[i], 0, 0, 0); }
+            if (RET) S[i] = S[i] * dcur; else S[i] = S[i] * *(const LAS f32x4*)(lds + RDVEC_OFF + (c % 3) * 512 + (16 * i + 4 * g) * 4);
+            if (i & 1) __builtin_amdgcn_sched_barrier(0);
+        }
+        if (SMP) {
+            float* p_ = s_out + (size_t)(first + c * stride) * HD * HD + (size_t)(4 * g) * HD + 16 * w + c16;
+#pragma unroll
+            for (int i = 0; i < 8; ++i) {
+#pragma unroll
+                for (int r = 0; r < 4; ++r) p_[(16 * i + r) * HD] = S[i][r]; }
+#pragma unroll
+            for (int i = 0; i < 8; ++i) S[i] = Sn[i];
+        }
+        { LAS float* st = (LAS float*)(lds + RSTAT_OFF + (c & 1) * RSTAT_BYTES);
+#pragma unroll
+          for (int ti = 0; ti < NT; ++ti) { const f32x4 o = O[ti]; float s2 = (o[0] * o[0] + o[1] * o[1]) + (o[2] * o[2] + o[3] * o[3]), s1 = (o[0] + o[1]) + (o[2] + o[3]);
+              s2 += __shfl_xor(s2, 16); s2 += __shfl_xor(s2, 32); if (RET) { s1 += __shfl_xor(s1, 16); s1 += __shfl_xor(s1, 32); }
+              if (g == 0 && ABL_ON(1)) { st[512 + (16 * ti + c16) * 8 + w] = s2; if (RET) st[(16 * ti + c16) * 8 + w] = s1; } } }
+        if (ABL_ON(32)) REC_PHASE1((c + 1) % 3, (c + 1) & 1);
+        REC_STOREQK(c + 2);
+        REC_STOREV(c + 1);
         RBAR();
-        bf16x8 bv[2];
-#pragma unroll
-        for (int ks = 0; ks < 2; ++ks) bv[ks] = cat8(lds_tr(tb + 32768 + tr_read_addr_16(l, w, ks, 0)), lds_tr(tb + 32768 + tr_read_addr_16(l, w, ks, 1)));
-        f32x4 O[4];
-#pragma unroll
-        for (int ti = 0; ti < 4; ++ti) O[ti] = (f32x4){0.f, 0.f, 0.f, 0.f};
-#pragma unroll
-        for (int k4 = 0; k4 < 4; ++k4) {
-            const bf16x8 bs = pack8(S[2 * k4], S[2 * k4 + 1]);
-#pragma unroll
-            for (int ti = 0; ti < 4; ++ti) {
-                const s16x4 lo = *(const LAS s16x4*)(tb + off_b(16 * ti + c16, 4 * k4 + (g >> 1)) + 8 * (g & 1)), hi = *(const LAS s16x4*)(tb + off_b(16 * ti + c16, 4 * k4 + 2 + (g >> 1)) + 8 * (g & 1));
-                O[ti] = __builtin_amdgcn_mfma_f32_16x16x32_bf16(cat8(lo, hi), bs, O[ti], 0, 0, 0); }
-        }
-#pragma unroll
-        for (int ti = 0; ti < 4; ++ti)
-#pragma unroll
-            for (int ks = 0; ks < 2; ++ks) if (ks <= (ti >> 1)) {
-                const bf16x8 ap = *(const LAS bf16x8*)(lds + RP_OFF + (16 * ti + c16) * RP_STRIDE + (32 * ks + 8 * g) * 2);
-                O[ti] = __builtin_amdgcn_mfma_f32_16x16x32_bf16(ap, bv[ks], O[ti], 0, 0, 0); }
-#pragma unroll
-        for (int i = 0; i < 8; ++i) {
-#pragma unroll
-            for (int ks = 0; ks < 2; ++ks) { const bf16x8 ak = cat8(lds_tr(tb + 16384 + tr_read_addr_16(l, i, ks, 0)), lds_tr(tb + 16384 + tr_read_addr_16(l, i, ks, 1)));
-                S[i] = __builtin_amdgcn_mfma_f32_16x16x32_bf16(ak, bv[ks], S[i], 0, 0, 0); }
-            if (RET) S[i] = S[i] * dconst; else S[i] = S[i] * *(const LAS f32x4*)(lds + RDVEC_OFF + buf * 512 + (16 * i + 4 * g) * 4);
-            if (i & 1) __builtin_amdgcn_sched_barrier(0);
-        }
-        LAS float* st = (LAS float*)(lds + RSTAT_OFF + buf * 512);
-#pragma unroll
-        for (int ti = 0; ti < 4; ++ti)
-#pragma unroll
-            for (int r = 0; r < 4; ++r) { const float o = O[ti][r]; const float s2 = row16_sum(o * o); float s1 = 0.f; if (RET) s1 = row16_sum(o);
-                if (c16 == 0) { if (RET) __hip_atomic_fetch_add(st + 16 * ti + 4 * g + r, s1, __ATOMIC_RELAXED, __HIP_MEMORY_SCOPE_WORKGROUP);
-                                __hip_atomic_fetch_add(st + 64 + 16 * ti + 4 * g + r, s2, __ATOMIC_RELAXED, __HIP_MEMORY_SCOPE_WORKGROUP); } }
-        if (c + 1 < 32) REC_STORE(buf ^ 1);
-        RBAR();
-#pragma unroll
-        for (int ti = 0; ti < 4; ++ti) {
-            const f32x4 m1 = *(const LAS f32x4*)(lds + RSTAT_OFF + buf * 512 + (16 * ti + 4 * g) * 4), m2 = *(const LAS f32x4*)(lds + RSTAT_OFF + buf * 512 + 256 + (16 * ti + 4 * g) * 4);
-            const s16x4 gs = lds_tr(tb + 49152 + off_b(16 * ti + 4 * g + (c16 >> 2), 2 * w + ((c16 & 3) >> 1)) + 8 * (c16 & 1));
-#pragma unroll
-            for (int r = 0; r < 4; ++r) {
-                float val;
-                if (RET) { const float mu = m1[r] * (1.0f / HD); const float var = fmaxf(m2[r] * (1.0f / HD) - mu * mu, 0.f); val = (O[ti][r] - mu) * (1.0f / sqrtf(var + 1e-6f)); }
-                else val = O[ti][r] * (1.0f / sqrtf(m2[r] * (1.0f / HD) + 1e-6f));
-                OHAT[(size_t)(row_base + c * 64 + 16 * ti + 4 * g + r) * D + hp * HD + 16 * w + c16] = (bf16)f2bf(val * nw * bf2f((unsigned short)gs[r])); }
-        }
-        if (tid < 128) *(LAS float*)(lds + RSTAT_OFF + (buf ^ 1) * 512 + tid * 4) = 0.f;
-        if (c + 2 < 32) REC_LOAD(c + 2);
-        if (c + 1 < 32) REC_PHASE1(buf ^ 1);
-    }
-#pragma unroll
-    for (int i = 0; i < 8; ++i)
-#pragma unroll
-        for (int r = 0; r < 4; ++r) s_out[(size_t)(16 * i + 4 * g + r) * HD + 16 * w + c16] = S[i][r];
+        { LAS float* st = (LAS float*)(lds + RSTAT_OFF + (c & 1) * RSTAT_BYTES);
+          const int row0_ = REC_ROW0(c);
+          char* ob = (char*)OHAT + ((size_t)(row0_ >> 4) * 128 + (RET ? 64 : 0) + REC_HEAD(c) * 16) * 256 + (SMP ? (row0_ & 8) * 16 : 0);
+          if (SMP && c16 >= 8) ob = (char*)dummy;
+#pragma unroll
+          for (int ti = 0; ti < NT; ++ti) {
+              const f32x4 a2 = *(const LAS f32x4*)(st + 512 + (16 * ti + c16) * 8), b2 = *(const LAS f32x4*)(st + 512 + (16 * ti + c16) * 8 + 4);
+              const float m2 = ((a2[0] + a2[1]) + (a2[2] + a2[3])) + ((b2[0] + b2[1]) + (b2[2] + b2[3])); float mu = 0.f, rs;
+              if (RET) { const f32x4 a1 = *(const LAS f32x4*)(st + (16 * ti + c16) * 8), b1 = *(const LAS f32x4*)(st + (16 * ti + c16) * 8 + 4);
+                  mu = (((a1[0] + a1[1]) + (a1[2] + a1[3])) + ((b1[0] + b1[1]) + (b1[2] + b1[3]))) * (1.0f / HD); rs = __builtin_amdgcn_rsqf(fmaxf(m2 * (1.0f / HD) - mu * mu, 0.f) + 1e-6f); }
+              else rs = __builtin_amdgcn_rsqf(m2 * (1.0f / HD) + 1e-6f);
+              const f32x4 o = (O[ti] - mu) * rs * nw;
+              v2u ow; ow.x = pg8::cvt_pk_bf16(o[0] * bflo(pg[ti].x), o[1] * bfhi(pg[ti].x)); ow.y = pg8::cvt_pk_bf16(o[2] * bflo(pg[ti].y), o[3] * bfhi(pg[ti].y));
+              if (ABL_ON(2)) *(v2u*)(ob + (size_t)ti * (128 * 256) + ooff) = ow; } }
+    }
+    if (!SMP) {
+#pragma unroll
+        for (int i = 0; i < 8; ++i)
+#pragma unroll
+            for (int r = 0; r < 4; ++r) s_out[(size_t)(16 * i + 4 * g + r) * HD + 16 * w + c16] = S[i][r];
+    }
     RBAR();
-#undef REC_LOAD
-#undef REC_STORE
+#undef ABL_ON
+#undef REC_ROW0
+#undef REC_UB
+#undef REC_HEAD
+#undef REC_LOADQK
+#undef REC_STOREQK
+#undef REC_LOADV
+#undef REC_STOREV
+#undef REC_LOADG
+#undef REC_LOADS
 #undef REC_PTILE
 #undef REC_PHASE1
-}
-
-__device__ __forceinline__ float group_sum128(float v, LAS float* red, int d) {
-#pragma unroll
-    for (int o = 32; o > 0; o >>= 1) v += __shfl_xor(v, o);
-    __syncthreads();
-    if ((d & 63) == 0) red[d >> 6] = v;
-    __syncthreads();
-    return red[0] + red[1];
-}
-template <bool RET>
-__device__ __forceinline__ void rec_item(LAS float* scr, const bf16* RB, const float* DVS, const float* normw, const float* s_in, float* s_out, bf16* ohat, int seq, int h, int kh, int d) {
-    LAS float* sq = scr; LAS float* sk = scr + 128; LAS float* po = scr + 384; LAS float* red = scr + 640 + 2 * kh;
-    float S[64];
-    { const float* p = s_in + (size_t)(kh * 64) * HD + d;
-#pragma unroll
-      for (int k8 = 0; k8 < 8; ++k8) {
-#pragma unroll
-          for (int j = 0; j < 8; ++j) S[8 * k8 + j] = p[j * HD];
-          p += 8 * HD; asm volatile("" : "+v"(p)); } }
-    const int hp = (RET ? 4 : 0) + h, row0 = MP + seq * TS;
-    const float nw = normw[d];
-    for (int t = 0; t < TS; ++t) {
-        const bf16* pr = RB + (size_t)(row0 + t) * INW + hp * 512;
-        const float qv = bf2f(pr[d]), kv = bf2f(pr[128 + d]), v = bf2f(pr[256 + d]), gs = bf2f(pr[384 + d]);
-        __syncthreads();
-        if (kh == 0) { sq[d] = qv; sk[d] = kv; }
-        __syncthreads();
-        float o = 0.f;
-#pragma unroll
-        for (int k = 0; k < 64; ++k) { S[k] = fmaf(sk[kh * 64 + k], v, S[k]); o = fmaf(S[k], sq[kh * 64 + k], o); }
-        po[kh * 128 + d] = o;
-        __syncthreads();
-        o = po[d] + po[128 + d];
-        float res;
-        if (!RET) { const float ss = group_sum128(o * o, red, d); res = o * (1.0f / sqrtf(ss * (1.0f / HD) + 1e-6f)); }
-        else { const float mu = group_sum128(o, red, d) * (1.0f / HD); const float xc = o - mu; const float var = group_sum128(xc * xc, red, d) * (1.0f / HD); res = xc * (1.0f / sqrtf(var + 1e-6f)); }
-        if (kh == 0) ohat[(size_t)(row0 + t) * D + hp * HD + d] = (bf16)f2bf(res * nw * gs);
-    }
-    const float dconst = RET ? exp2f(8.0f * log2f(1.0f - exp2f(-5.0f - (float)h))) : 1.0f;
-    __syncthreads();
-    if (!RET && kh == 0) sq[d] = DVS[((size_t)(seq * 4 + h)) * 128 + d];
-    __syncthreads();
-    { float* p = s_out + (size_t)(kh * 64) * HD + d;
-#pragma unroll
-      for (int k8 = 0; k8 < 8; ++k8) {
-#pragma unroll
-          for (int j = 0; j < 8; ++j) { const float dd = RET ? dconst : sq[kh * 64 + 8 * k8 + j]; p[j * HD] = S[8 * k8 + j] * dd; }
-          p += 8 * HD; asm volatile("" : "+v"(p)); } }
 }
 
 struct Args { const float* in[17]; float* out; unsigned char* ws; };
@@ -632,6 +652,7 @@
     const int gw = vcu * NWAVES + wave, NGW = G * NWAVES;
 
 #if PH_MASK & 1
+    _Pragma("unroll") for (int rep_ = 0; rep_ < REPS(0); ++rep_) {
     {
         LAS float* scr = (LAS float*)(lds + RING_OFF + wave * 16384);
         constexpr int I_IN = (D / 64) * (INW / 32), I_OUT = (D / 64) * (D / 32), I_UP = (D / 64) * (UPW / 32), I_DN = (DFF / 64) * (D / 32);
@@ -653,8 +674,10 @@
     }
     xcd_barrier(bar);
 
+    }
 #endif
 #if PH_MASK & 2
+    _Pragma("unroll") for (int rep_ = 0; rep_ < REPS(1); ++rep_) {
     {
         pg8::Gemm g{XB, WIN, M, INW, D}; pg8::StaticOrder S; S.init(M, INW, G, bx);
         pg8::EpiPrep E{PROJ, SS1, LBT, (const float*)ROPE, DVP, DVS};
@@ -662,38 +685,41 @@
     }
     xcd_barrier(bar);
 
+    }
 #endif
 #if PH_MASK & 4
+    _Pragma("unroll") for (int rep_ = 0; rep_ < REPS(2); ++rep_) {
     {
-        if (bx < 64) {
+        if (bx < 64) { if (rep_ == 0) {
             const int b = (bx >> 2) & 7, h = bx & 3;
-            if (bx < 32) rec_chain<false>(lds, PROJ, DVP, hgrn_norm_w, out_hgp + (size_t)(b * 4 + h) * HD * HD, OHAT, b, h);
-            else rec_chain<true>(lds, PROJ, DVP, ret_norm_w, out_rtp + (size_t)(b * 4 + h) * HD * HD, OHAT, b, h);
-        } else {
-            int t2 = threadIdx.x; asm volatile("" : "+v"(t2));
-            const int grp = t2 >> 8, kh = (t2 >> 7) & 1, d = t2 & 127;
-            LAS float* scr = (LAS float*)(lds + RING_OFF) + grp * 1024;
-            for (int q = bx - 64; q < 512; q += G - 64) {
-                if (q < 256) { const int it = q * 2 + grp, seq = it >> 2, h = it & 3;
-                    rec_item<false>(scr, PROJ, DVS, hgrn_norm_w, state_hgrn + (size_t)it * HD * HD, out_hgs + (size_t)it * HD * HD, OHAT, seq, h, kh, d); }
-                else { const int it = (q - 256) * 2 + grp, seq = it >> 2, h = it & 3;
-                    rec_item<true>(scr, PROJ, DVS, ret_norm_w, state_ret + (size_t)it * HD * HD, out_rts + (size_t)it * HD * HD, OHAT, seq, h, kh, d); }
-            }
+            if (bx < 32) rec_core<false, false>(lds, PROJ, DVP, hgrn_norm_w, nullptr, out_hgp + (size_t)(b * 4 + h) * HD * HD, OHAT, (bf16*)SS1, h, b, 0, 32);
+            else rec_core<true, false>(lds, PROJ, DVP, ret_norm_w, nullptr, out_rtp + (size_t)(b * 4 + h) * HD * HD, OHAT, (bf16*)SS1, h, b, 0, 32);
+        } else if (REP_SEL & 1) {
+            const int b = (bx >> 2) & 7, h = bx & 3; float* sdum = (float*)(ws + 236 * MiB) + (size_t)bx * HD * HD;
+            if (bx < 32) rec_core<false, false, REP_ABL>(lds, PROJ, DVP, hgrn_norm_w, nullptr, sdum, XB, (bf16*)SS1, h, b, 0, 32);
+            else rec_core<true, false, REP_ABL>(lds, PROJ, DVP, ret_norm_w, nullptr, sdum, XB, (bf16*)SS1, h, b, 0, 32);
+        } } else if (rep_ == 0 || (REP_SEL & 2)) {
+            const int idx = bx - 64, nw_ = G - 64;
+            const int cnt = idx < 512 ? (512 - idx + nw_ - 1) / nw_ : 0;
+            if (cnt > 0) { rec_core<false, true>(lds, PROJ, DVS, hgrn_norm_w, state_hgrn, out_hgs, OHAT, (bf16*)SS1, 0, idx, nw_, cnt);
+                           rec_core<true, true>(lds, PROJ, DVS, ret_norm_w, state_ret, out_rts, OHAT, (bf16*)SS1, 0, idx, nw_, cnt); }
         }
     }
     xcd_barrier(bar);
 
+    }
 #endif
 #if PH_MASK & 8
     {
         pg8::Gemm g{OHAT, WOUT, M, D, D}; pg8::StaticOrder S; S.init(M, D, G, bx);
         pg8::EpiResF32 E{x_prompt, x_sample, out_y, XB, SS2};
-        pg8::gemm_phase<pg8::EpiResF32, pg8::StaticOrder, true, true>(lds + RING_OFF, g, S, E);
+        pg8::gemm_phase<pg8::EpiResF32, pg8::StaticOrder, true, true, true>(lds + RING_OFF, g, S, E);
     }
     xcd_barrier(bar);
 
 #endif
 #if PH_MASK & 16
+    _Pragma("unroll") for (int rep_ = 0; rep_ < REPS(4); ++rep_) {
     for (int half = 0; half < NHALF; ++half) {
         {
             pg8::Gemm g{XB, WUP + (size_t)half * UPH_W * D, M, UPH_W, D}; pg8::StaticOrder S; S.init(M, UPH_W, G, bx);
@@ -733,6 +759,7 @@
         xcd_barrier(bar);
     }
 
+    }
 #endif
 #if PH_MASK & 32
     {
```
